# Performance work log

Hardware: AMD Instinct MI355X
Metric: run time of the kernel (lower is better)

Reference implementation:

```python
"""One inference step of a 4-layer hybrid recurrent decoder trunk with parallel head groups.

Every layer: x <- x + W_out [HGRN2 | RG-LRU | GLA | Mamba-2 SSD](RMSNorm(x) W_in); one final RMSNorm.
The same weights serve a prompt group (fresh sequences, zero initial state, positions 0..SEQ-1)
and a sample group (running sequences carrying recurrent / conv state for PAST_LEN earlier tokens).

Inputs
  x_prompt          (BATCH, SEQ, D_MODEL)
  x_sample          (DEC_BATCH, DEC_SEQ, D_MODEL)
  state_hgrn        (DEPTH, DEC_BATCH, HG_HEADS, HG_DK, HG_DV)          HGRN2 matrix state
  state_rglru       (DEPTH, DEC_BATCH, BRANCH)                          RG-LRU hidden vector
  state_rglru_conv  (DEPTH, DEC_BATCH, CONV_W - 1, BRANCH)              last 3 pre-conv rows
  state_gla         (DEPTH, DEC_BATCH, GLA_HEADS, GLA_DK, GLA_DV)       GLA matrix state
  state_ssd         (DEPTH, DEC_BATCH, SSD_HEADS, SSD_HEADDIM, SSD_DSTATE)
  state_ssd_conv    (DEPTH, DEC_BATCH, CONV_W - 1, SSD_CONV_DIM)        last 3 pre-conv x/B/C rows
  weights stacked over DEPTH (see setup_inputs), rms_final (D_MODEL,)
Output tuple
  (y_prompt (BATCH, SEQ, D_MODEL), y_sample (DEC_BATCH, DEC_SEQ, D_MODEL),
   new_hgrn_p, new_rglru_p, new_rglru_conv_p, new_gla_p, new_ssd_p, new_ssd_conv_p,   leading (DEPTH, BATCH)
   new_hgrn_s, new_rglru_s, new_rglru_conv_s, new_gla_s, new_ssd_s, new_ssd_conv_s)   leading (DEPTH, DEC_BATCH)
  each new state has the layout of the matching state_* input.
"""
import math
import jax
import jax.numpy as jnp
from jax import lax
import numpy as np

D_MODEL = 2048
BATCH = 4
SEQ = 2048
DEPTH = 4
DEC_BATCH = 128
DEC_SEQ = 1

D_MIX = 2 * D_MODEL
BRANCH = D_MIX // 4
CONV_W = 4
EPS = 1e-6
TINY = 1e-30

HG_HEADS = 8
HG_DK = 128
HG_DV = BRANCH // HG_HEADS
HG_FDIM = HG_HEADS * HG_DK
HG_CHUNK = 16

RG_BLOCKS = 8
RG_BW = BRANCH // RG_BLOCKS
RG_C = 8.0

GLA_HEADS = 4
GLA_KDIM = BRANCH // 2
GLA_DK = GLA_KDIM // GLA_HEADS
GLA_DV = BRANCH // GLA_HEADS
GLA_RANK = 16
GLA_TAU = 16.0
GLA_CHUNK = 16

SSD_HEADDIM = 64
SSD_HEADS = BRANCH // SSD_HEADDIM
SSD_GROUPS = 2
SSD_DSTATE = 128
SSD_CONV_DIM = BRANCH + 2 * SSD_GROUPS * SSD_DSTATE
SSD_CHUNK = 64

IN_SIZES = (HG_FDIM, HG_FDIM, BRANCH, BRANCH,
            BRANCH, BRANCH,
            GLA_KDIM, GLA_KDIM, BRANCH, BRANCH, GLA_RANK,
            BRANCH, SSD_CONV_DIM, SSD_HEADS)
N_IN = sum(IN_SIZES)
IN_SPLIT_POINTS = tuple(int(v) for v in np.cumsum(IN_SIZES)[:-1])


def rmsnorm(x, w):
    xf = x.astype(jnp.float32)
    y = xf * lax.rsqrt(jnp.mean(xf * xf, axis=-1, keepdims=True) + EPS)
    return (y * w.astype(jnp.float32)).astype(x.dtype)


def group_rmsnorm(x, w, groups):
    shp = x.shape
    xg = x.astype(jnp.float32).reshape(shp[:-1] + (groups, shp[-1] // groups))
    xg = xg * lax.rsqrt(jnp.mean(xg * xg, axis=-1, keepdims=True) + EPS)
    return xg.reshape(shp) * w.astype(jnp.float32)


def pad_time(a, t_pad):
    extra = t_pad - a.shape[1]
    if extra == 0:
        return a
    widths = [(0, 0)] * a.ndim
    widths[1] = (0, extra)
    return jnp.pad(a, widths)


def causal_conv(x, buf, w, b):
    seq = x.shape[1]
    xc = jnp.concatenate([buf.astype(x.dtype), x], axis=1)
    y = xc[:, 0:seq] * w[0]
    for j in range(1, CONV_W):
        y = y + xc[:, j:j + seq] * w[j]
    return y + b, xc[:, seq:]


def chunked_gated_linear_attention(q, k, v, log_f, s0, chunk):
    '''Per-token causal recurrence S_t = diag(f_t) S_{t-1} + k_t v_t^T, o_t = S_t^T q_t,
    evaluated in blocks of `chunk` positions. q,k,log_f: (B,T,H,K); v: (B,T,H,V); s0: (B,H,K,V).'''
    bsz, seq, nh, dk = q.shape
    dv = v.shape[-1]
    c = min(chunk, seq)
    n = -(-seq // c)
    t_pad = n * c
    q, k, v, log_f = (pad_time(a, t_pad) for a in (q, k, v, log_f))
    rs = lambda a: a.reshape(bsz, n, c, nh, a.shape[-1])
    q, k, v, log_f = rs(q), rs(k), rs(v), rs(log_f)
    b = jnp.cumsum(log_f, axis=2)
    b_last = b[:, :, -1:]
    b_ref = b[:, :, c // 2:c // 2 + 1]
    q_rel = q * jnp.exp(b - b_ref)
    k_rel = k * jnp.exp(b_ref - b)
    q_in = q * jnp.exp(b)
    k_end = k * jnp.exp(b_last - b)
    causal = jnp.tril(jnp.ones((c, c), dtype=bool))
    scores = jnp.einsum('bnthk,bnshk->bnhts', q_rel, k_rel)
    scores = jnp.where(causal, scores, 0.0)
    o_intra = jnp.einsum('bnhts,bnshv->bnthv', scores, v)
    decay = jnp.exp(b_last[:, :, 0])

    def step(s, inp):
        qc, kc, vc, dc = inp
        o = jnp.einsum('bthk,bhkv->bthv', qc, s)
        s = dc[..., None] * s + jnp.einsum('bshk,bshv->bhkv', kc, vc)
        return s, o

    xs = tuple(jnp.moveaxis(a, 1, 0) for a in (q_in, k_end, v, decay))
    s_fin, o_inter = lax.scan(step, s0.astype(jnp.float32), xs)
    o = o_intra + jnp.moveaxis(o_inter, 0, 1)
    return o.reshape(bsz, t_pad, nh, dv)[:, :seq], s_fin


def ssd_chunked(x, dt, a_head, b_in, c_in, d_skip, s0, chunk):
    '''Mamba-2 SSD: S_t = exp(dt_t A) S_{t-1} + dt_t x_t B_t^T, y_t = S_t C_t + D x_t.
    x: (B,T,H,P); dt: (B,T,H); b_in,c_in: (B,T,G,N); s0: (B,H,P,N).'''
    bsz, seq, nh, hp = x.shape
    ng, ds = b_in.shape[2], b_in.shape[3]
    r = nh // ng
    c = min(chunk, seq)
    n = -(-seq // c)
    t_pad = n * c
    x, dt, b_in, c_in = (pad_time(a, t_pad) for a in (x, dt, b_in, c_in))
    xr = x.reshape(bsz, n, c, ng, r, hp)
    dtr = dt.reshape(bsz, n, c, ng, r)
    br = b_in.reshape(bsz, n, c, ng, ds)
    cr = c_in.reshape(bsz, n, c, ng, ds)
    cum = jnp.cumsum(dtr * a_head.reshape(ng, r), axis=2)
    xdt = xr * dtr[..., None]
    causal = jnp.tril(jnp.ones((c, c), dtype=bool))[None, None, :, :, None, None]
    seg = cum[:, :, :, None] - cum[:, :, None, :]
    lmat = jnp.where(causal, jnp.exp(jnp.where(causal, seg, 0.0)), 0.0)
    cb = jnp.einsum('bctgd,bcsgd->bcgts', cr, br)
    y_intra = jnp.einsum('bcgts,bctsgr,bcsgrp->bctgrp', cb, lmat, xdt)
    dec_in = jnp.exp(cum)
    w_end = jnp.exp(cum[:, :, -1:] - cum)
    dec_chunk = jnp.exp(cum[:, :, -1])

    def step(s, inp):
        cc, di, bc, wc, xc, dc = inp
        y = jnp.einsum('btgd,btgr,bgrpd->btgrp', cc, di, s)
        s = dc[..., None, None] * s + jnp.einsum('bsgd,bsgr,bsgrp->bgrpd', bc, wc, xc)
        return s, y

    s_init = s0.astype(jnp.float32).reshape(bsz, ng, r, hp, ds)
    xs = tuple(jnp.moveaxis(a, 1, 0) for a in (cr, dec_in, br, w_end, xdt, dec_chunk))
    s_fin, y_inter = lax.scan(step, s_init, xs)
    y = y_intra + jnp.moveaxis(y_inter, 0, 1) + xr * d_skip.reshape(ng, r)[..., None]
    return y.reshape(bsz, t_pad, nh, hp)[:, :seq], s_fin.reshape(bsz, nh, hp, ds)


def _linear_combine(e1, e2):
    a1, b1 = e1
    a2, b2 = e2
    return a1 * a2, a2 * b1 + b2


def rg_lru(x, h0, w_r, b_r, w_i, b_i, lam):
    '''Griffin RG-LRU: h_t = a_t h_{t-1} + sqrt(1 - a_t^2) (i_t x_t), a_t = sigmoid(lam)^(c r_t).'''
    bsz, seq, width = x.shape
    xb = x.reshape(bsz, seq, RG_BLOCKS, RG_BW)
    r = jax.nn.sigmoid(jnp.einsum('btni,nij->btnj', xb, w_r) + b_r).reshape(bsz, seq, width)
    i = jax.nn.sigmoid(jnp.einsum('btni,nij->btnj', xb, w_i) + b_i).reshape(bsz, seq, width)
    log_a = -RG_C * r * jax.nn.softplus(-lam.astype(jnp.float32))
    a = jnp.exp(log_a)
    u = jnp.sqrt(jnp.maximum(-jnp.expm1(2.0 * log_a), 0.0)) * (i * x)
    u = u.at[:, 0].add(a[:, 0] * h0.astype(jnp.float32))
    _, h = lax.associative_scan(_linear_combine, (a, u), axis=1)
    return h, h[:, -1]


def hybrid_layer(x, s_hg, s_rg, s_rgc, s_gla, s_ssd, s_ssdc, lb,
                 rms_w, w_in, hg_norm, rg_conv_w, rg_conv_b, rg_w_r, rg_b_r,
                 rg_w_i, rg_b_i, rg_lambda, gla_w_up, gla_b_up, gla_norm,
                 ssd_conv_w, ssd_conv_b, ssd_dt_bias, ssd_a_log, ssd_d, ssd_norm, w_out):
    bsz, seq, _ = x.shape
    silu = jax.nn.silu
    heads = lambda a, nh: a.reshape(bsz, seq, nh, a.shape[-1] // nh)
    h = rmsnorm(x, rms_w)
    proj = jnp.einsum('btd,de->bte', h, w_in).astype(jnp.float32)
    (hg_q, hg_f, hg_i, hg_g, rg_x, rg_g, gl_q, gl_k, gl_v, gl_g, gl_a,
     ss_z, ss_xbc, ss_dt) = jnp.split(proj, IN_SPLIT_POINTS, axis=-1)

    lb = lb.astype(jnp.float32)
    f_gate = lb + (1.0 - lb) * jax.nn.sigmoid(hg_f)
    log_f = jnp.log(jnp.maximum(f_gate, TINY))
    k_hg = (1.0 - lb) * jax.nn.sigmoid(-hg_f)
    o_hg, s_hg_new = chunked_gated_linear_attention(
        heads(silu(hg_q), HG_HEADS), heads(k_hg, HG_HEADS), heads(hg_i, HG_HEADS),
        heads(log_f, HG_HEADS), s_hg, HG_CHUNK)
    y_hg = group_rmsnorm(o_hg.reshape(bsz, seq, BRANCH), hg_norm, HG_HEADS) * silu(hg_g)

    rg_xc, s_rgc_new = causal_conv(rg_x, s_rgc, rg_conv_w, rg_conv_b)
    h_rg, s_rg_new = rg_lru(rg_xc, s_rg, rg_w_r, rg_b_r, rg_w_i, rg_b_i, rg_lambda)
    y_rg = h_rg * silu(rg_g)

    log_a = jax.nn.log_sigmoid(jnp.einsum('btr,rk->btk', gl_a, gla_w_up) + gla_b_up) / GLA_TAU
    o_gl, s_gla_new = chunked_gated_linear_attention(
        heads(gl_q * GLA_DK ** -0.5, GLA_HEADS), heads(gl_k, GLA_HEADS), heads(gl_v, GLA_HEADS),
        heads(log_a, GLA_HEADS), s_gla, GLA_CHUNK)
    y_gl = group_rmsnorm(o_gl.reshape(bsz, seq, BRANCH), gla_norm, GLA_HEADS) * silu(gl_g)

    xbc, s_ssdc_new = causal_conv(ss_xbc, s_ssdc, ssd_conv_w, ssd_conv_b)
    xbc = silu(xbc)
    ss_x, ss_b, ss_c = jnp.split(xbc, (BRANCH, BRANCH + SSD_GROUPS * SSD_DSTATE), axis=-1)
    dt = jax.nn.softplus(ss_dt + ssd_dt_bias)
    a_head = -jnp.exp(ssd_a_log.astype(jnp.float32))
    y_ss, s_ssd_new = ssd_chunked(heads(ss_x, SSD_HEADS), dt, a_head, heads(ss_b, SSD_GROUPS),
                                  heads(ss_c, SSD_GROUPS), ssd_d, s_ssd, SSD_CHUNK)
    y_ss = group_rmsnorm(y_ss.reshape(bsz, seq, BRANCH) * silu(ss_z), ssd_norm, SSD_GROUPS)

    mix = jnp.concatenate([y_hg, y_rg, y_gl, y_ss], axis=-1).astype(w_out.dtype)
    x = x + jnp.einsum('bte,ed->btd', mix, w_out).astype(x.dtype)
    return x, (s_hg_new, s_rg_new, s_rgc_new, s_gla_new, s_ssd_new, s_ssdc_new)


def run_trunk(x, st_hg, st_rg, st_rgc, st_gla, st_ssd, st_ssdc, lb_all, layer_weights, rms_final):
    new = ([], [], [], [], [], [])
    for l in range(DEPTH):
        x, states = hybrid_layer(x, st_hg[l], st_rg[l], st_rgc[l], st_gla[l], st_ssd[l], st_ssdc[l],
                                 lb_all[l], *(w[l] for w in layer_weights))
        for lst, s in zip(new, states):
            lst.append(s)
    y = rmsnorm(x, rms_final)
    return y, tuple(jnp.stack(lst) for lst in new)


def setup_inputs(seed: int = 0) -> dict:
    key = jax.random.key(seed)
    ks = list(jax.random.split(key, 40))
    f32 = jnp.float32
    nrm = lambda shape, scale: scale * jax.random.normal(ks.pop(), shape, f32)
    x_prompt = nrm((BATCH, SEQ, D_MODEL), 1.0)
    x_sample = nrm((DEC_BATCH, DEC_SEQ, D_MODEL), 1.0)
    state_hgrn = nrm((DEPTH, DEC_BATCH, HG_HEADS, HG_DK, HG_DV), 0.5)
    state_rglru = nrm((DEPTH, DEC_BATCH, BRANCH), 0.5)
    state_rglru_conv = nrm((DEPTH, DEC_BATCH, CONV_W - 1, BRANCH), 1.0)
    state_gla = nrm((DEPTH, DEC_BATCH, GLA_HEADS, GLA_DK, GLA_DV), 0.5)
    state_ssd = nrm((DEPTH, DEC_BATCH, SSD_HEADS, SSD_HEADDIM, SSD_DSTATE), 0.1)
    state_ssd_conv = nrm((DEPTH, DEC_BATCH, CONV_W - 1, SSD_CONV_DIM), 1.0)
    rms_in = 1.0 + nrm((DEPTH, D_MODEL), 0.02)
    w_in = nrm((DEPTH, D_MODEL, N_IN), D_MODEL ** -0.5)
    hgrn_lower_bounds = 1.0 + nrm((DEPTH, HG_FDIM), 0.1)
    hgrn_norm = 1.0 + nrm((DEPTH, BRANCH), 0.02)
    rglru_conv_w = nrm((DEPTH, CONV_W, BRANCH), CONV_W ** -0.5)
    rglru_conv_b = nrm((DEPTH, BRANCH), 0.01)
    rglru_w_r = nrm((DEPTH, RG_BLOCKS, RG_BW, RG_BW), RG_BW ** -0.5)
    rglru_b_r = nrm((DEPTH, RG_BLOCKS, RG_BW), 0.01)
    rglru_w_i = nrm((DEPTH, RG_BLOCKS, RG_BW, RG_BW), RG_BW ** -0.5)
    rglru_b_i = nrm((DEPTH, RG_BLOCKS, RG_BW), 0.01)
    u = jax.random.uniform(ks.pop(), (DEPTH, BRANCH), f32, 0.9, 0.999)
    a_base = u ** (1.0 / RG_C)
    rglru_lambda = jnp.log(a_base) - jnp.log1p(-a_base)
    gla_w_up = nrm((DEPTH, GLA_RANK, GLA_KDIM), GLA_RANK ** -0.5)
    gla_b_up = nrm((DEPTH, GLA_KDIM), 0.01)
    gla_norm = 1.0 + nrm((DEPTH, BRANCH), 0.02)
    ssd_conv_w = nrm((DEPTH, CONV_W, SSD_CONV_DIM), CONV_W ** -0.5)
    ssd_conv_b = nrm((DEPTH, SSD_CONV_DIM), 0.01)
    dt0 = jnp.exp(jax.random.uniform(ks.pop(), (DEPTH, SSD_HEADS), f32, math.log(1e-3), math.log(1e-1)))
    ssd_dt_bias = dt0 + jnp.log(-jnp.expm1(-dt0))
    ssd_a_log = jnp.log(jax.random.uniform(ks.pop(), (DEPTH, SSD_HEADS), f32, 1.0, 16.0))
    ssd_d = 1.0 + nrm((DEPTH, SSD_HEADS), 0.01)
    ssd_norm = 1.0 + nrm((DEPTH, BRANCH), 0.02)
    w_out = nrm((DEPTH, D_MIX, D_MODEL), D_MIX ** -0.5)
    rms_final = 1.0 + nrm((D_MODEL,), 0.02)
    return {'x_prompt': x_prompt, 'x_sample': x_sample,
            'state_hgrn': state_hgrn, 'state_rglru': state_rglru, 'state_rglru_conv': state_rglru_conv,
            'state_gla': state_gla, 'state_ssd': state_ssd, 'state_ssd_conv': state_ssd_conv,
            'rms_in': rms_in, 'w_in': w_in, 'hgrn_lower_bounds': hgrn_lower_bounds, 'hgrn_norm': hgrn_norm,
            'rglru_conv_w': rglru_conv_w, 'rglru_conv_b': rglru_conv_b,
            'rglru_w_r': rglru_w_r, 'rglru_b_r': rglru_b_r, 'rglru_w_i': rglru_w_i, 'rglru_b_i': rglru_b_i,
            'rglru_lambda': rglru_lambda, 'gla_w_up': gla_w_up, 'gla_b_up': gla_b_up, 'gla_norm': gla_norm,
            'ssd_conv_w': ssd_conv_w, 'ssd_conv_b': ssd_conv_b, 'ssd_dt_bias': ssd_dt_bias,
            'ssd_a_log': ssd_a_log, 'ssd_d': ssd_d, 'ssd_norm': ssd_norm, 'w_out': w_out,
            'rms_final': rms_final}


def reference(x_prompt, x_sample, state_hgrn, state_rglru, state_rglru_conv, state_gla,
              state_ssd, state_ssd_conv, rms_in, w_in, hgrn_lower_bounds, hgrn_norm,
              rglru_conv_w, rglru_conv_b, rglru_w_r, rglru_b_r, rglru_w_i, rglru_b_i,
              rglru_lambda, gla_w_up, gla_b_up, gla_norm, ssd_conv_w, ssd_conv_b,
              ssd_dt_bias, ssd_a_log, ssd_d, ssd_norm, w_out, rms_final):
    p = jax.nn.softmax(hgrn_lower_bounds.astype(jnp.float32), axis=0)
    lb_all = jnp.cumsum(p, axis=0) - p[0:1]
    layer_weights = (rms_in, w_in, hgrn_norm, rglru_conv_w, rglru_conv_b, rglru_w_r, rglru_b_r,
                     rglru_w_i, rglru_b_i, rglru_lambda, gla_w_up, gla_b_up, gla_norm,
                     ssd_conv_w, ssd_conv_b, ssd_dt_bias, ssd_a_log, ssd_d, ssd_norm, w_out)
    zeros = lambda s: jnp.zeros((DEPTH, BATCH) + s.shape[2:], jnp.float32)
    y_prompt, (p_hg, p_rg, p_rgc, p_gla, p_ssd, p_ssdc) = run_trunk(
        x_prompt, zeros(state_hgrn), zeros(state_rglru), zeros(state_rglru_conv), zeros(state_gla),
        zeros(state_ssd), zeros(state_ssd_conv), lb_all, layer_weights, rms_final)
    y_sample, (s_hg, s_rg, s_rgc, s_gla, s_ssd, s_ssdc) = run_trunk(
        x_sample, state_hgrn, state_rglru, state_rglru_conv, state_gla, state_ssd, state_ssd_conv,
        lb_all, layer_weights, rms_final)
    return (y_prompt, y_sample, p_hg, p_rg, p_rgc, p_gla, p_ssd, p_ssdc,
            s_hg, s_rg, s_rgc, s_gla, s_ssd, s_ssdc)
```

## Files before the change

kernel.hip:

```cpp
#include <hip/hip_runtime.h>
#include <cstdio>
#include <cstdint>

#ifndef MK_ONE_LAUNCH
#define MK_ONE_LAUNCH 1
#endif

#ifndef PROBE_LONG_REP
#define PROBE_LONG_REP 1
#endif
#ifndef PROBE_RG_REP
#define PROBE_RG_REP PROBE_LONG_REP
#endif
#ifndef PROBE_G1_NOEPI
#define PROBE_G1_NOEPI 0
#endif
#ifndef PROBE_G2
#define PROBE_G2 0
#endif
#ifndef PROBE_G1
#define PROBE_G1 1
#endif
#define LAS __attribute__((address_space(3)))
#define DI __device__ __forceinline__

constexpr int D_MODEL = 2048, NB = 4, SEQ = 2048, DEPTH = 4, DEC = 128;
constexpr int BRANCH = 1024, D_MIX = 4096;
constexpr int TP = NB * SEQ;
constexpr int TT = TP + DEC;
constexpr int M_PAD = 8448;
constexpr int N_IN = 11808;
constexpr int LDP = 12544;
constexpr int N_MAIN = 12288;
constexpr int PST = 128 * LDP;
constexpr float EPS = 1e-6f, TINY = 1e-30f;
constexpr int C_HGQ = 0, C_HGF = 1024, C_HGI = 2048, C_HGG = 3072, C_RGX = 4096, C_RGG = 5120, C_GLQ = 6144, C_GLK = 6656, C_GLV = 7168, C_GLG = 8192,
              C_GLF = 9216, C_SSZ = 9728, C_XBC = 10752, C_DT = 12288;
constexpr int SRC_GLA = 9216, SRC_SSZ = 9232, SRC_DT = 11792;
enum { I_XP = 0, I_XS, I_SHG, I_SRG, I_SRGC, I_SGLA, I_SSSD, I_SSSDC, I_RMS, I_WIN, I_LB, I_HGN, I_RCW, I_RCB, I_WR, I_BR, I_WI, I_BI, I_LAM,
       I_GWU, I_GBU, I_GLN, I_SCW, I_SCB, I_DTB, I_ALOG, I_SD, I_SSN, I_WOUT, I_RMSF, N_INPUTS };
constexpr size_t O_YP = 0, O_YS = (size_t)TP * D_MODEL, O_HG_P = O_YS + (size_t)DEC * D_MODEL,
    O_RG_P = O_HG_P + (size_t)DEPTH * NB * 131072, O_RGC_P = O_RG_P + (size_t)DEPTH * NB * 1024, O_GLA_P = O_RGC_P + (size_t)DEPTH * NB * 3072,
    O_SSD_P = O_GLA_P + (size_t)DEPTH * NB * 131072, O_SSDC_P = O_SSD_P + (size_t)DEPTH * NB * 131072, O_HG_S = O_SSDC_P + (size_t)DEPTH * NB * 4608,
    O_RG_S = O_HG_S + (size_t)DEPTH * DEC * 131072, O_RGC_S = O_RG_S + (size_t)DEPTH * DEC * 1024, O_GLA_S = O_RGC_S + (size_t)DEPTH * DEC * 3072,
    O_SSD_S = O_GLA_S + (size_t)DEPTH * DEC * 131072, O_SSDC_S = O_SSD_S + (size_t)DEPTH * DEC * 131072, O_END = O_SSDC_S + (size_t)DEPTH * DEC * 4608;
constexpr size_t MiB = 1u << 20;
constexpr size_t WS_CTL = 0, CTL_ZERO_BYTES = 2 * MiB, WS_LB = 2 * MiB, WS_WIN = 3 * MiB, WS_WOUT = 199 * MiB, WS_XB = 263 * MiB, WS_PROJ = 296 * MiB,
    WS_DTB = 492 * MiB, WS_MIX = 493 * MiB, WS_PROJS = 559 * MiB, WS_XBCS = 584 * MiB, WS_END = 608 * MiB;
static_assert(WS_WIN + (size_t)DEPTH * LDP * D_MODEL * 2 <= WS_WOUT && WS_WOUT + (size_t)DEPTH * D_MODEL * D_MIX * 2 <= WS_XB && WS_XB + (size_t)M_PAD * D_MODEL * 2 <= WS_PROJ &&
              WS_PROJ + (size_t)TP * LDP * 2 <= WS_DTB && WS_DTB + (size_t)TP * 16 * 4 <= WS_MIX &&
              WS_MIX + (size_t)M_PAD * D_MIX * 2 <= WS_PROJS && WS_PROJS + (size_t)4 * DEC * LDP * 4 <= WS_XBCS && WS_XBCS + (size_t)TP * 1536 * 2 <= WS_END, "ws map");
constexpr int CW_BAR = 4096, CW_QCTR = 16384, CW_XPRE = 24576  , CW_STATS = 32768, CW_ROWSQ = 262144;
static_assert(CW_STATS + DEPTH * TP * 6 <= CW_ROWSQ && (size_t)(CW_ROWSQ + (DEPTH + 1) * M_PAD) * 4 <= CTL_ZERO_BYTES, "ctl map");
constexpr int LDS_BYTES = 147456, MISC_OFF = LDS_BYTES - 256;
constexpr int NPHASE = 2 + 4 * DEPTH;

typedef unsigned short bf16_t;
typedef short bf16x8 __attribute__((ext_vector_type(8)));
typedef float f32x4 __attribute__((ext_vector_type(4)));
typedef float f32x2 __attribute__((ext_vector_type(2)));
typedef float f32x16 __attribute__((ext_vector_type(16)));
typedef unsigned u32x4 __attribute__((ext_vector_type(4)));
typedef unsigned u32x2 __attribute__((ext_vector_type(2)));
typedef __bf16 bf16v2 __attribute__((ext_vector_type(2)));

DI unsigned pk2(float lo, float hi) { const f32x2 v = {lo, hi}; return __builtin_bit_cast(unsigned, __builtin_convertvector(v, bf16v2)); }
DI unsigned f2bf(float f) { return pk2(f, 0.f) & 0xffffu; }
DI float bflo(unsigned u) { return __builtin_bit_cast(float, u << 16); }
DI float bfhi(unsigned u) { return __builtin_bit_cast(float, u & 0xffff0000u); }
DI float bf1(bf16_t u) { return __builtin_bit_cast(float, (unsigned)u << 16); }
DI float ex2(float x) { return __builtin_amdgcn_exp2f(x); }
DI float lg2(float x) { return __builtin_amdgcn_logf(x); }
DI float rcp(float x) { return __builtin_amdgcn_rcpf(x); }
constexpr float LOG2E = 1.4426950408889634f, LN2 = 0.6931471805599453f;
DI float fexp(float x) { return ex2(x * LOG2E); }
DI float flog(float x) { return lg2(x) * LN2; }
DI float sigm(float x) { return rcp(1.0f + fexp(-x)); }
DI float silu(float x) { return x * sigm(x); }
DI float sigm_fast(float x) { return sigm(x); }
DI float silu_fast(float x) { return silu(x); }
DI float log1p_pos(float e) { const float a = e * (1.0f - e * (0.5f - e * (0.33333334f - 0.25f * e))), b = flog(1.0f + e); return e < 0.03f ? a : b; }
DI float softplus(float x) { return fmaxf(x, 0.f) + log1p_pos(fexp(-fabsf(x))); }
DI float neg_expm1(float x) { const float a = -x * (1.0f + 0.5f * x * (1.0f + 0.33333334f * x * (1.0f + 0.25f * x * (1.0f + 0.2f * x)))), b = 1.0f - fexp(x); return fabsf(x) < 0.25f ? a : b; }
DI float row_rstd(const float* rowsq, int row) { return __builtin_amdgcn_rsqf(rowsq[row] * (1.0f / D_MODEL) + EPS); }
DI float clampf(float x, float lo, float hi) { return fminf(fmaxf(x, lo), hi); }
DI float shx(float v, int mask, int lane) { return __builtin_bit_cast(float, __builtin_amdgcn_ds_bpermute((lane ^ mask) << 2, __builtin_bit_cast(int, v))); }
DI float shup(float v, int o, int lane) { return __builtin_bit_cast(float, __builtin_amdgcn_ds_bpermute((lane >= o ? lane - o : lane) << 2, __builtin_bit_cast(int, v))); }
DI float wave_sum(float v, int lane) {
#pragma unroll
    for (int o = 1; o < 64; o <<= 1) v += shx(v, o, lane);
    return v;
}

struct Params { const float* in[N_INPUTS]; float* out; unsigned char* ws; int ph_lo, ph_hi; };
static_assert(sizeof(Params) == N_INPUTS * 8 + 8 + 8 + 8, "no padding holes in Params");
typedef const __attribute__((address_space(4))) Params* KP;
DI KP get_params() { auto kp = __builtin_amdgcn_kernarg_segment_ptr(); asm volatile("" : "+s"(kp)); return (KP)kp; }
DI int get_tid(int wv) { int ln; asm volatile("v_mbcnt_lo_u32_b32 %0, -1, 0\n\tv_mbcnt_hi_u32_b32 %0, -1, %0" : "=v"(ln)); return (wv << 6) | ln; }

#define XB_TMO      128
#define XB_XCNT(j)  (256  + 64 * (j))
#define XB_XSUB(j)  (1280 + 64 * (j))
#define XB_XGEN(j)  (2304 + 64 * (j))
#define XB_TOP      3328
#define XB_TOPGEN   3392
#define XCD_BAR_WORDS 3456
#define XB_SPIN_CAP (1u << 20)
DI unsigned xb_ld(unsigned* p)              { return __hip_atomic_load(p, __ATOMIC_RELAXED, __HIP_MEMORY_SCOPE_AGENT); }
DI unsigned xb_add(unsigned* p, unsigned v) { return __hip_atomic_fetch_add(p, v, __ATOMIC_RELAXED, __HIP_MEMORY_SCOPE_AGENT); }
DI unsigned xb_xcc_id() { return (unsigned)__builtin_amdgcn_s_getreg((3 << 11) | 20) & 0xFu; }
#define XB_SPIN(cond, bar) do { unsigned _sp = 0; while (cond) { __builtin_amdgcn_s_sleep(1); \
    if ((++_sp & 255u) == 0u) { if (xb_ld(&(bar)[XB_TMO])) break; if (_sp > XB_SPIN_CAP) { atomicAdd(&(bar)[XB_TMO], 1u); break; } } } } while (0)
struct XcdBarrier { unsigned* bar; unsigned x; volatile LAS unsigned* st; };
DI XcdBarrier xcd_barrier_post(unsigned* bar, volatile LAS unsigned* st, int tid) {
    XcdBarrier b; b.bar = bar; b.x = xb_xcc_id(); b.st = st;
    if (tid == 0) (void)xb_add(&bar[XB_XCNT(b.x)], 1u);
    return b;
}
DI void xcd_barrier_complete(unsigned* bar, unsigned x, unsigned& nloc, unsigned& nx) {
    const unsigned G = gridDim.x * gridDim.y * gridDim.z;
    unsigned sum, cnt, mine, sp = 0u;
    for (;;) {
        sum = 0u; cnt = 0u; mine = 0u;
#pragma unroll
        for (unsigned j = 0; j < 16; ++j) { const unsigned c = xb_ld(&bar[XB_XCNT(j)]); sum += c; cnt += (c > 0u) ? 1u : 0u; mine = (j == x) ? c : mine; }
        if (sum == G) break;
        __builtin_amdgcn_s_sleep(1);
        if ((++sp & 255u) == 0u) { if (xb_ld(&bar[XB_TMO])) break; if (sp > XB_SPIN_CAP) { atomicAdd(&bar[XB_TMO], 1u); break; } }
    }
    nloc = mine > 0u ? mine : 1u; nx = cnt > 0u ? cnt : 1u;
}
DI void xcd_barrier(const XcdBarrier& b, int wv) {
    asm volatile("s_waitcnt vmcnt(0)" ::: "memory");
    __syncthreads();
    if (get_tid(wv) == 0) {
        unsigned* bar = b.bar;
        __builtin_amdgcn_s_waitcnt(0);
        unsigned nloc = b.st[0], nx = b.st[1];
        if (nloc == 0u) { xcd_barrier_complete(bar, b.x, nloc, nx); b.st[0] = nloc; b.st[1] = nx; }
        const unsigned old = xb_add(&bar[XB_XSUB(b.x)], 1u);
        const unsigned gen = old / nloc;
        if (old + 1u == (gen + 1u) * nloc) {
            __builtin_amdgcn_fence(__ATOMIC_RELEASE, "agent");
            asm volatile("s_waitcnt vmcnt(0)" ::: "memory");
            const unsigned og = xb_add(&bar[XB_TOP], 1u);
            const unsigned tg = og / nx;
            if (og + 1u == (tg + 1u) * nx) xb_add(&bar[XB_TOPGEN], 1u);
            else XB_SPIN(xb_ld(&bar[XB_TOPGEN]) == tg, bar);
            __builtin_amdgcn_fence(__ATOMIC_ACQUIRE, "agent");
            xb_add(&bar[XB_XGEN(b.x)], 1u);
            asm volatile("s_waitcnt vmcnt(0)" ::: "memory");
        } else {
            XB_SPIN(xb_ld(&bar[XB_XGEN(b.x)]) == gen, bar);
            __builtin_amdgcn_fence(__ATOMIC_ACQUIRE, "agent");
            asm volatile("s_waitcnt vmcnt(0)" ::: "memory");
        }
    }
    __syncthreads();
}

namespace pg8 {
constexpr int BM = 256, BK = 64, HALF = 128, HTB = HALF * BK * 2, STAGE_BYTES = 8 * HTB, NXCD = 8, WGM = 8;
DI int lds_byte(int r, int c) { const int st = (r >> 4) * 2 + (c >> 5), rr = r & 15, cc = c & 31, ob = rr * 64 + cc * 2; return st * 1024 + (ob ^ (((ob >> 9) & 1) << 5)); }
DI void stage_rc(int b, int& R, int& C) { const int st = b / 1024, sb = b % 1024, swz = sb ^ (((sb >> 9) & 1) << 5); R = (st >> 1) * 16 + swz / 64; C = (st & 1) * 32 + (swz % 64) / 2; }
DI int perm32(int rho) { const int n = rho >> 4, i = rho & 15; return 8 * (i >> 2) + 4 * n + (i & 3); }
struct Unit { int pm, pn; };
struct Gemm { const bf16_t* A; const bf16_t* Bt; int M, N, K, lda, ldb; };
struct StaticOrder {
    int nM, nN, nwg, G, c, rep = 1;
    DI void init(int M, int N, int G_, int c_) { nM = M / BM; nN = N / BM; nwg = nM * nN; G = G_; c = c_; }
    DI bool next(int i, Unit& u) const {
        const long L = (long)(i / rep) * G + c; if (L >= nwg) return false;
        int wgid = (int)L; { const int q = nwg / NXCD, r = nwg % NXCD, xcd = wgid % NXCD, off = wgid / NXCD; wgid = (xcd < r ? xcd * (q + 1) : r * (q + 1) + (xcd - r) * q) + off; }
        const int nig = WGM * nN, gid = wgid / nig, fm = gid * WGM, gsz = (nM - fm) < WGM ? (nM - fm) : WGM;
        u.pm = fm + ((wgid % nig) % gsz); u.pn = (wgid % nig) / gsz; return true;
    }
    DI void a_ready(const Unit&) const {}
    DI void done(const Unit&) const {}
};
struct EpiProj {
    static constexpr bool PERM = true, TWICE = PROBE_G1_NOEPI != 0;
    bf16_t* P; const float* lb; const float* hgn; const float* gln; const float* bup; const float* rsq;
    template <int MODE>
    DI void body(const f32x4 (&acc)[2][2][4][2], bf16_t* prow, const float* vec, float scale, const float (&rs)[2][4]) const {
        f32x4 cv[2][2];
#pragma unroll
        for (int bj = 0; bj < 2; ++bj) { cv[bj][0] = (f32x4){1.f, 1.f, 1.f, 1.f}; cv[bj][1] = cv[bj][0];
            if constexpr (MODE >= 2) { cv[bj][0] = *(const f32x4*)(vec + bj * HALF); cv[bj][1] = *(const f32x4*)(vec + bj * HALF + 4); } }
#pragma unroll
        for (int bj = 0; bj < 2; ++bj) {
            const f32x4 c0 = cv[bj][0], c1 = cv[bj][1];
#pragma unroll
            for (int ai = 0; ai < 2; ++ai)
#pragma unroll
                for (int m = 0; m < 4; ++m) {
                    f32x4 a = acc[ai][bj][m][0] * rs[ai][m], b = acc[ai][bj][m][1] * rs[ai][m];
                    if constexpr (MODE == 0) { a = a * scale; b = b * scale; }
                    else if constexpr (MODE == 1) { a = (f32x4){silu(a.x), silu(a.y), silu(a.z), silu(a.w)}; b = (f32x4){silu(b.x), silu(b.y), silu(b.z), silu(b.w)}; }
                    else if constexpr (MODE == 2) { a = (f32x4){silu(a.x), silu(a.y), silu(a.z), silu(a.w)} * c0; b = (f32x4){silu(b.x), silu(b.y), silu(b.z), silu(b.w)} * c1; }
                    else if constexpr (MODE == 3) {
#define LOGF(x, l) flog(fmaxf((l) + (1.0f - (l)) * sigm(x), TINY))
                        a = (f32x4){LOGF(a.x, c0.x), LOGF(a.y, c0.y), LOGF(a.z, c0.z), LOGF(a.w, c0.w)}; b = (f32x4){LOGF(b.x, c1.x), LOGF(b.y, c1.y), LOGF(b.z, c1.z), LOGF(b.w, c1.w)};
#undef LOGF
                    } else {
#define LSIG(x, bb) (-0.0625f * (fmaxf(-((x) + (bb)), 0.f) + flog(1.0f + fexp(-fabsf((x) + (bb))))))
                        a = (f32x4){LSIG(a.x, c0.x), LSIG(a.y, c0.y), LSIG(a.z, c0.z), LSIG(a.w, c0.w)}; b = (f32x4){LSIG(b.x, c1.x), LSIG(b.y, c1.y), LSIG(b.z, c1.z), LSIG(b.w, c1.w)};
#undef LSIG
                    }
                    u32x4 w4; w4.x = pk2(a.x, a.y); w4.y = pk2(a.z, a.w); w4.z = pk2(b.x, b.y); w4.w = pk2(b.z, b.w);
                    *(u32x4*)(prow + (size_t)(ai * HALF + m * 16) * LDP + bj * HALF) = w4;
                }
        }
    }
    DI void operator()(const f32x4 (&acc)[2][2][4][2], const Unit& u, int wr, int wc, int fr, int fq) const {
        const int col = u.pn * BM + wc * 32 + 8 * fq;
        bf16_t* prow = P + (size_t)(u.pm * BM + wr * 64 + fr) * LDP + col;
        float rs[2][4];
#pragma unroll
        for (int ai = 0; ai < 2; ++ai)
#pragma unroll
            for (int m = 0; m < 4; ++m) rs[ai][m] = rsq[u.pm * BM + wr * 64 + fr + ai * HALF + m * 16];
#pragma unroll
        for (int ai = 0; ai < 2; ++ai)
#pragma unroll
            for (int m = 0; m < 4; ++m) rs[ai][m] = __builtin_amdgcn_rsqf(rs[ai][m] * (1.0f / D_MODEL) + EPS);
        const int pn = u.pn;
        if (pn < 4) body<1>(acc, prow, nullptr, 1.f, rs);
        else if (pn < 8) body<3>(acc, prow, lb + (col - C_HGF), 1.f, rs);
        else if (pn < 12) body<0>(acc, prow, nullptr, 1.f, rs);
        else if (pn < 16) body<2>(acc, prow, hgn + (col - C_HGG), 1.f, rs);
        else if (pn < 20) body<0>(acc, prow, nullptr, 1.f, rs);
        else if (pn < 24) body<1>(acc, prow, nullptr, 1.f, rs);
        else if (pn < 26) body<0>(acc, prow, nullptr, 0.08838834764831845f, rs);
        else if (pn < 32) body<0>(acc, prow, nullptr, 1.f, rs);
        else if (pn < 36) body<2>(acc, prow, gln + (col - C_GLG), 1.f, rs);
        else if (pn < 38) body<4>(acc, prow, bup + (col - C_GLF), 1.f, rs);
        else if (pn < 42) body<1>(acc, prow, nullptr, 1.f, rs);
        else body<0>(acc, prow, nullptr, 1.f, rs);
    }
};
struct EpiSample {
    static constexpr bool PERM = false, TWICE = false;
    float* PS;
    DI void operator()(const f32x4 (&acc)[2][2][4][2], const Unit& u, int wr, int wc, int fr, int fq) const {
        const int row0 = wr * 64 + fr, col0 = u.pn * BM + wc * 32 + 4 * fq;
#pragma unroll
        for (int m = 0; m < 4; ++m) { float* op = PS + (size_t)(row0 + m * 16) * LDP + col0;
#pragma unroll
            for (int bj = 0; bj < 2; ++bj)
#pragma unroll
                for (int n = 0; n < 2; ++n) *(f32x4*)(op + bj * HALF + n * 16) = acc[0][bj][m][n]; }
    }
};
struct EpiResid {
    static constexpr bool PERM = true, TWICE = false;
    bf16_t* xb; float* rsq_next;
    DI void operator()(const f32x4 (&acc)[2][2][4][2], const Unit& u, int wr, int wc, int fr, int fq) const {
        const int row0 = u.pm * BM + wr * 64 + fr, col0 = u.pn * BM + wc * 32 + 8 * fq;
#pragma unroll
        for (int ai = 0; ai < 2; ++ai) {
            u32x4 ob[4][2];
#pragma unroll
            for (int m = 0; m < 4; ++m)
#pragma unroll
                for (int bj = 0; bj < 2; ++bj) ob[m][bj] = *(const u32x4*)(xb + (size_t)(row0 + ai * HALF + m * 16) * D_MODEL + col0 + bj * HALF);
#pragma unroll
            for (int m = 0; m < 4; ++m) { const int row = row0 + ai * HALF + m * 16; bf16_t* xp = xb + (size_t)row * D_MODEL + col0; float ss = 0.f;
#pragma unroll
                for (int bj = 0; bj < 2; ++bj) { const u32x4 o = ob[m][bj]; const f32x4 a = acc[ai][bj][m][0], b = acc[ai][bj][m][1];
                    const float x0 = bflo(o.x) + a.x, x1 = bfhi(o.x) + a.y, x2 = bflo(o.y) + a.z, x3 = bfhi(o.y) + a.w, x4 = bflo(o.z) + b.x, x5 = bfhi(o.z) + b.y, x6 = bflo(o.w) + b.z, x7 = bfhi(o.w) + b.w;
                    ss += ((x0 * x0 + x1 * x1) + (x2 * x2 + x3 * x3)) + ((x4 * x4 + x5 * x5) + (x6 * x6 + x7 * x7));
                    u32x4 n4; n4.x = pk2(x0, x1); n4.y = pk2(x2, x3); n4.z = pk2(x4, x5); n4.w = pk2(x6, x7); *(u32x4*)(xp + bj * HALF) = n4; }
                const int lane = fq * 16 + fr; ss += shx(ss, 16, lane); ss += shx(ss, 32, lane);
                if (fq == 0) atomicAdd(rsq_next + row, ss); }
        }
    }
};
struct OneUnit {
    int pm, pn, have;
    DI bool next(int i, Unit& u) const { if (i != 0 || !have) return false; u.pm = pm; u.pn = pn; return true; }
    DI void a_ready(const Unit&) const {}
    DI void done(const Unit&) const {}
};
template <class Epi, class Sched>
DI void gemm_phase(LAS unsigned char* lds, const Gemm g, const Sched& S, const Epi& E, int wv) {
    const int tid = get_tid(wv), wid = wv, lane = tid & 63, wr = wid >> 2, wc = wid & 3, fr = lane & 15, fq = lane >> 4;
    const int K = g.K, nt = K / BK;
    unsigned voffA[2], voffB[2];
#pragma unroll
    for (int i = 0; i < 2; ++i) { int R, C; stage_rc(tid * 16 + i * 8192, R, C); const int Rb = Epi::PERM ? ((R & ~31) + perm32(R & 31)) : R;
        voffA[i] = (unsigned)(R * g.lda + C) * 2u; voffB[i] = (unsigned)(Rb * g.ldb + C) * 2u; }
    const size_t kstep = (size_t)(BK * 2);
    const size_t hstepA = (size_t)HALF * g.lda * 2, hstepB = (size_t)HALF * g.ldb * 2;
    const size_t tstepA = 2 * hstepA, tstepB = 2 * hstepB;
    const unsigned ldsw = (unsigned)wid * 1024u;
    const int aoff = lds_byte(wr * 64 + fr, fq * 8), boff = lds_byte(wc * 32 + fr, fq * 8);
#define PG8_SA(b, h) (((b) * 2 + (h)) * HTB)
#define PG8_SB(b, h) ((4 + (b) * 2 + (h)) * HTB)
#define PG8_STAGE(bufoff, gbase, voff) do { _Pragma("unroll") for (int _i = 0; _i < 2; ++_i) \
        __builtin_amdgcn_global_load_lds((const unsigned*)((const char*)(gbase) + (voff)[_i]), (LAS unsigned*)(lds + (bufoff) + ldsw + _i * 8192), 16, 0, 0); } while (0)
#define PG8_LDA(dst, b, h) do { _Pragma("unroll") for (int m = 0; m < 4; ++m) _Pragma("unroll") for (int k = 0; k < 2; ++k) dst[m][k] = *(const LAS bf16x8*)(lds + PG8_SA(b, h) + aoff + m * 2048 + k * 1024); } while (0)
#define PG8_LDB(dst, b, h) do { _Pragma("unroll") for (int n = 0; n < 2; ++n) _Pragma("unroll") for (int k = 0; k < 2; ++k) dst[n][k] = *(const LAS bf16x8*)(lds + PG8_SB(b, h) + boff + n * 2048 + k * 1024); } while (0)
#define PG8_MMA(ai, bj, At, Bt) do { __builtin_amdgcn_s_setprio(1); _Pragma("unroll") for (int m = 0; m < 4; ++m) _Pragma("unroll") for (int n = 0; n < 2; ++n) _Pragma("unroll") for (int k = 0; k < 2; ++k) \
        acc[ai][bj][m][n] = __builtin_amdgcn_mfma_f32_16x16x32_bf16(Bt[n][k], At[m][k], acc[ai][bj][m][n], 0, 0, 0); __builtin_amdgcn_s_setprio(0); } while (0)
#define PG8_WAIT_V(n) asm volatile("s_waitcnt vmcnt(" #n ")" ::: "memory")
#define PG8_WAIT_L(n) asm volatile("s_waitcnt lgkmcnt(" #n ")" ::: "memory")
#define PG8_BAR __builtin_amdgcn_s_barrier()
#define PG8_SCHED __builtin_amdgcn_sched_barrier(0)
    Unit cur, nxt; int ui = 0;
    if (!S.next(0, cur)) return;
    f32x4 acc[2][2][4][2];
#pragma unroll
    for (int a = 0; a < 2; ++a)
#pragma unroll
        for (int b = 0; b < 2; ++b)
#pragma unroll
            for (int m = 0; m < 4; ++m)
#pragma unroll
                for (int n = 0; n < 2; ++n) acc[a][b][m][n] = (f32x4){0.f, 0.f, 0.f, 0.f};
    bf16x8 At[4][2], B0[2][2], B1[2][2];
    const char* cA = (const char*)g.A + (size_t)cur.pm * tstepA; const char* cB = (const char*)g.Bt + (size_t)cur.pn * tstepB;
    S.a_ready(cur);
    PG8_STAGE(PG8_SB(0, 0), cB, voffB); PG8_STAGE(PG8_SA(0, 0), cA, voffA); PG8_STAGE(PG8_SB(0, 1), cB + hstepB, voffB); PG8_STAGE(PG8_SA(0, 1), cA + hstepA, voffA);
    if (wr == 1) PG8_BAR;
    PG8_WAIT_V(4); PG8_BAR;
    PG8_STAGE(PG8_SB(1, 0), cB + kstep, voffB); PG8_STAGE(PG8_SA(1, 0), cA + kstep, voffA); PG8_STAGE(PG8_SB(1, 1), cB + hstepB + kstep, voffB);
    PG8_WAIT_V(6); PG8_BAR;
    for (;;) {
        const bool has_next = S.next(ui + 1, nxt);
        const char* nA = has_next ? (const char*)g.A + (size_t)nxt.pm * tstepA : cA; const char* nB = has_next ? (const char*)g.Bt + (size_t)nxt.pn * tstepB : cB;
        for (int t = 0; t < nt; t += 2) {
            const bool last = (t == nt - 2);
            const char* a1 = cA + (size_t)(t + 1) * kstep;
            const char* a2 = last ? nA : cA + (size_t)(t + 2) * kstep; const char* b2 = last ? nB : cB + (size_t)(t + 2) * kstep;
            const char* a3 = a2 + kstep; const char* b3 = b2 + kstep;
            if (last && has_next) S.a_ready(nxt);
            PG8_LDB(B0, 0, 0); PG8_SCHED; PG8_LDA(At, 0, 0); PG8_STAGE(PG8_SA(1, 1), a1 + hstepA, voffA);
            PG8_WAIT_L(8); PG8_BAR; PG8_WAIT_L(0); PG8_MMA(0, 0, At, B0); PG8_BAR; PG8_SCHED;
            PG8_LDB(B1, 0, 1); PG8_STAGE(PG8_SB(0, 0), b2, voffB);
            PG8_BAR; PG8_WAIT_L(0); PG8_MMA(0, 1, At, B1); PG8_BAR;
            PG8_LDA(At, 0, 1); PG8_STAGE(PG8_SA(0, 0), a2, voffA);
            PG8_BAR; PG8_WAIT_L(0); PG8_MMA(1, 0, At, B0); PG8_BAR; PG8_SCHED;
            PG8_STAGE(PG8_SB(0, 1), b2 + hstepB, voffB);
            PG8_WAIT_V(6); PG8_BAR; PG8_MMA(1, 1, At, B1); PG8_BAR;
            PG8_LDB(B0, 1, 0); PG8_SCHED; PG8_LDA(At, 1, 0); PG8_STAGE(PG8_SA(0, 1), a2 + hstepA, voffA);
            PG8_WAIT_L(8); PG8_BAR; PG8_WAIT_L(0); PG8_MMA(0, 0, At, B0); PG8_BAR; PG8_SCHED;
            PG8_LDB(B1, 1, 1); PG8_STAGE(PG8_SB(1, 0), b3, voffB);
            PG8_BAR; PG8_WAIT_L(0); PG8_MMA(0, 1, At, B1); PG8_BAR;
            PG8_LDA(At, 1, 1); PG8_STAGE(PG8_SA(1, 0), a3, voffA);
            PG8_BAR; PG8_WAIT_L(0); PG8_MMA(1, 0, At, B0); PG8_BAR; PG8_SCHED;
            PG8_STAGE(PG8_SB(1, 1), b3 + hstepB, voffB);
            PG8_WAIT_V(6); PG8_BAR; PG8_MMA(1, 1, At, B1); PG8_BAR;
        }
        E(acc, cur, wr, wc, fr, fq);
        if constexpr (Epi::TWICE) {
#pragma unroll
            for (int a = 0; a < 2; ++a)
#pragma unroll
                for (int b = 0; b < 2; ++b) asm volatile("" : "+v"(acc[a][b][0][0]), "+v"(acc[a][b][0][1]), "+v"(acc[a][b][1][0]), "+v"(acc[a][b][1][1]), "+v"(acc[a][b][2][0]), "+v"(acc[a][b][2][1]), "+v"(acc[a][b][3][0]), "+v"(acc[a][b][3][1]) :: "memory");
            E(acc, cur, wr, wc, fr, fq); }
        S.done(cur);
        if (!has_next) break;
#pragma unroll
        for (int a = 0; a < 2; ++a)
#pragma unroll
            for (int b = 0; b < 2; ++b)
#pragma unroll
                for (int m = 0; m < 4; ++m)
#pragma unroll
                    for (int n = 0; n < 2; ++n) acc[a][b][m][n] = (f32x4){0.f, 0.f, 0.f, 0.f};
        cur = nxt; cA = nA; cB = nB; ++ui;
    }
    PG8_WAIT_V(0);
    if (wr == 0) PG8_BAR;
    PG8_BAR;
#undef PG8_SA
#undef PG8_SB
#undef PG8_STAGE
#undef PG8_LDA
#undef PG8_LDB
#undef PG8_MMA
#undef PG8_WAIT_V
#undef PG8_WAIT_L
#undef PG8_BAR
#undef PG8_SCHED
}
}

struct Ctx {
    KP kp; const float* const __attribute__((address_space(4)))* in; float* out; unsigned char* ws;
    LAS unsigned char* lds;
    int tid, lane, wave, G, wg;
    float* lb; bf16_t* win; bf16_t* wout; bf16_t* xb; bf16_t* proj; float* projs; float* dtb; bf16_t* mix; bf16_t* xbcs; float* rowsq; unsigned* ctl;
};
DI Ctx make_ctx(int wv) {
    extern __shared__ __attribute__((aligned(16))) unsigned char lds_raw[];
    Ctx c; c.kp = get_params(); c.in = c.kp->in; c.out = c.kp->out; c.ws = c.kp->ws;
    c.lds = (LAS unsigned char*)lds_raw;
    asm volatile("" : "+s"(wv));
    int wg = blockIdx.x; asm volatile("" : "+s"(wg));
    c.tid = get_tid(wv); c.lane = c.tid & 63; c.wave = wv; c.G = gridDim.x; c.wg = wg;
    unsigned char* ws = c.ws;
    c.ctl = (unsigned*)(ws + WS_CTL); c.lb = (float*)(ws + WS_LB); c.win = (bf16_t*)(ws + WS_WIN); c.wout = (bf16_t*)(ws + WS_WOUT); c.xb = (bf16_t*)(ws + WS_XB);
    c.proj = (bf16_t*)(ws + WS_PROJ); c.projs = (float*)(ws + WS_PROJS); c.dtb = (float*)(ws + WS_DTB); c.mix = (bf16_t*)(ws + WS_MIX); c.xbcs = (bf16_t*)(ws + WS_XBCS); c.rowsq = (float*)(c.ctl + CW_ROWSQ);
    return c;
}

DI void p0_transpose_item(const float* W, int ldw, int k0, int n0, bf16_t* WT, int K, int drow0, LAS float* scr, int lane, const float* ksc) {
    float t[32];
#pragma unroll
    for (int i = 0; i < 32; ++i) t[i] = W[(size_t)(k0 + 2 * i + (lane >> 5)) * ldw + n0 + (lane & 31)];
#pragma unroll
    for (int i = 0; i < 32; ++i) scr[(2 * i + (lane >> 5)) * 33 + (lane & 31)] = t[i];
    const int c = lane & 7;
    f32x4 s0 = (f32x4){1.f, 1.f, 1.f, 1.f}, s1 = s0;
    if (ksc) { s0 = *(const f32x4*)(ksc + k0 + 8 * c); s1 = *(const f32x4*)(ksc + k0 + 8 * c + 4); }
    asm volatile("s_waitcnt lgkmcnt(0)" ::: "memory");
#pragma unroll
    for (int j = 0; j < 4; ++j) { const int n = (lane >> 3) + 8 * j; const LAS float* s = scr + (8 * c) * 33 + n;
        u32x4 o; o.x = pk2(s[0 * 33] * s0.x, s[1 * 33] * s0.y); o.y = pk2(s[2 * 33] * s0.z, s[3 * 33] * s0.w); o.z = pk2(s[4 * 33] * s1.x, s[5 * 33] * s1.y); o.w = pk2(s[6 * 33] * s1.z, s[7 * 33] * s1.w);
        *(u32x4*)(WT + (size_t)(drow0 + n) * K + k0 + 8 * c) = o; }
    asm volatile("s_waitcnt lgkmcnt(0)" ::: "memory");
}
DI void phase_prologue(int wv) {
    const Ctx c = make_ctx(wv);
    LAS float* scr = (LAS float*)(c.lds + c.wave * 16384);
    const int gw = c.wg * 8 + c.wave, NGW = c.G * 8;
    constexpr int NB1 = SRC_GLA / 32, NB2 = (SRC_DT - SRC_SSZ) / 32;
    constexpr int I_A = (D_MODEL / 64) * NB1, I_B = (D_MODEL / 64) * NB2, I_O = (D_MIX / 64) * (D_MODEL / 32), I_L = I_A + I_B + I_O;
    for (int it = gw; it < DEPTH * I_L; it += NGW) {
        const int l = it / I_L; int r = it % I_L;
        const float* win = c.in[I_WIN] + (size_t)l * D_MODEL * N_IN; bf16_t* wt = c.win + (size_t)l * LDP * D_MODEL; const float* rmsw = c.in[I_RMS] + (size_t)l * D_MODEL;
        if (r < I_A) { const int kb = r / NB1, nb = r % NB1; p0_transpose_item(win, N_IN, 64 * kb, 32 * nb, wt, D_MODEL, 32 * nb, scr, c.lane, rmsw); }
        else if (r < I_A + I_B) { r -= I_A; const int kb = r / NB2, nb = r % NB2; p0_transpose_item(win, N_IN, 64 * kb, SRC_SSZ + 32 * nb, wt, D_MODEL, C_SSZ + 32 * nb, scr, c.lane, rmsw); }
        else { r -= I_A + I_B; const int kb = r / (D_MODEL / 32), nb = r % (D_MODEL / 32);
            p0_transpose_item(c.in[I_WOUT] + (size_t)l * D_MIX * D_MODEL, D_MODEL, 64 * kb, 32 * nb, c.wout + (size_t)l * D_MODEL * D_MIX, D_MIX, 32 * nb, scr, c.lane, nullptr); }
    }
    const int gt = c.wg * 512 + c.tid, NGT = c.G * 512;
    for (int it = gw; it < DEPTH * 32 * 8; it += NGW) {
        const int l = it >> 8, kb = (it >> 3) & 31, nb = it & 7, k = kb * 64 + c.lane;
        const float* wr = c.in[I_WIN] + ((size_t)l * D_MODEL + k) * N_IN + SRC_GLA; const float* up = c.in[I_GWU] + (size_t)l * 16 * 512 + nb * 64;
        const f32x4 a0 = *(const f32x4*)wr, a1 = *(const f32x4*)(wr + 4), a2 = *(const f32x4*)(wr + 8), a3 = *(const f32x4*)(wr + 12);
        const float rk = c.in[I_RMS][(size_t)l * D_MODEL + k];
        bf16_t* dst = c.win + ((size_t)l * LDP + C_GLF + nb * 64) * D_MODEL + k;
#pragma unroll 4
        for (int n = 0; n < 64; ++n) {
            const float s = a0.x * up[n] + a0.y * up[512 + n] + a0.z * up[1024 + n] + a0.w * up[1536 + n] + a1.x * up[2048 + n] + a1.y * up[2560 + n] + a1.z * up[3072 + n] + a1.w * up[3584 + n]
                          + a2.x * up[4096 + n] + a2.y * up[4608 + n] + a2.z * up[5120 + n] + a2.w * up[5632 + n] + a3.x * up[6144 + n] + a3.y * up[6656 + n] + a3.z * up[7168 + n] + a3.w * up[7680 + n];
            dst[(size_t)n * D_MODEL] = (bf16_t)f2bf(s * rk); }
    }
    for (int i = gt; i < DEPTH * 16 * D_MODEL; i += NGT) {
        const int l = i / (16 * D_MODEL), e = i % (16 * D_MODEL), n = e / D_MODEL, k = e % D_MODEL;
        c.win[((size_t)l * LDP + C_DT + n) * D_MODEL + k] = (bf16_t)f2bf(c.in[I_WIN][((size_t)l * D_MODEL + k) * N_IN + SRC_DT + n] * c.in[I_RMS][(size_t)l * D_MODEL + k]);
    }
    constexpr int PADW = (LDP - C_DT - 16) * D_MODEL * 2 / 16;
    for (int i = gt; i < DEPTH * PADW; i += NGT) { const int l = i / PADW, r = i % PADW;
        ((u32x4*)(c.win + ((size_t)l * LDP + C_DT + 16) * D_MODEL))[r] = (u32x4){0u, 0u, 0u, 0u}; }
    constexpr int PADX = (M_PAD - TT) * D_MODEL * 2 / 16;
    for (int i = gt; i < PADX; i += NGT) ((u32x4*)(c.xb + (size_t)TT * D_MODEL))[i] = (u32x4){0u, 0u, 0u, 0u};
    for (int r = gw; r < TT; r += NGW) {
        const f32x4* x4 = (const f32x4*)(r < TP ? c.in[I_XP] + (size_t)r * D_MODEL : c.in[I_XS] + (size_t)(r - TP) * D_MODEL);
        u32x2* o = (u32x2*)(c.xb + (size_t)r * D_MODEL); float s = 0.f;
#pragma unroll
        for (int j = 0; j < 8; ++j) { const f32x4 v = x4[c.lane + 64 * j]; s += (v.x * v.x + v.y * v.y) + (v.z * v.z + v.w * v.w); u32x2 p; p.x = pk2(v.x, v.y); p.y = pk2(v.z, v.w); o[c.lane + 64 * j] = p; }
        s = wave_sum(s, c.lane);
        if (c.lane == 0) c.rowsq[r] = s;
    }
    for (int i = gt; i < 1024; i += NGT) {
        const float* p = c.in[I_LB];
        const float a0 = p[i], a1 = p[1024 + i], a2 = p[2048 + i], a3 = p[3072 + i];
        const float mx = fmaxf(fmaxf(a0, a1), fmaxf(a2, a3));
        const float e0 = expf(a0 - mx), e1 = expf(a1 - mx), e2 = expf(a2 - mx), e3 = expf(a3 - mx);
        const float inv = 1.0f / (e0 + e1 + e2 + e3);
        c.lb[i] = 0.f; c.lb[1024 + i] = e1 * inv; c.lb[2048 + i] = (e1 + e2) * inv; c.lb[3072 + i] = (e1 + e2 + e3) * inv;
    }
}

DI void phase_final_norm(int wv) {
    const Ctx c = make_ctx(wv);
    const int gw = c.wg * 8 + c.wave, NGW = c.G * 8;
    const f32x4* w4 = (const f32x4*)c.in[I_RMSF];
    for (int r = gw; r < TT; r += NGW) {
        const u32x2* x2 = (const u32x2*)(c.xb + (size_t)r * D_MODEL);
        const float rstd = row_rstd(c.rowsq + DEPTH * M_PAD, r);
        f32x4* o = (f32x4*)(c.out + O_YP + (size_t)r * D_MODEL);
#pragma unroll
        for (int j = 0; j < 8; ++j) { const u32x2 p = x2[c.lane + 64 * j]; const f32x4 w = w4[c.lane + 64 * j];
            o[c.lane + 64 * j] = (f32x4){bflo(p.x) * rstd * w.x, bfhi(p.x) * rstd * w.y, bflo(p.y) * rstd * w.z, bfhi(p.y) * rstd * w.w}; }
    }
}

DI float ps4(const float* p) { return (p[0] + p[PST]) + (p[2 * PST] + p[3 * PST]); }
DI float conv1(const float* prow, float rs, int col, int ch, int nch, const float* cw, const float* cb, const float* buf) {
    return cb[ch] + cw[ch] * buf[ch] + cw[nch + ch] * buf[nch + ch] + cw[2 * nch + ch] * buf[2 * nch + ch] + cw[3 * nch + ch] * (ps4(prow + col + ch) * rs);
}
constexpr int SM_Q = 0, SM_K = 1024, SM_F = 2048, SM_V = 3072, SM_O = 4096, SM_WS = 5120, SM_PART = 5376;
DI void sample_item(const Ctx& c, int l, int s, int type) {
    LAS float* sm = (LAS float*)c.lds;
    LAS float* QS = sm + SM_Q; LAS float* KS = sm + SM_K; LAS float* FS = sm + SM_F; LAS float* VS = sm + SM_V; LAS float* OS_ = sm + SM_O; LAS float* WSUM = sm + SM_WS;
    const int tid = get_tid(c.wave), lane = tid & 63, w = c.wave;
    const float* pr = c.projs + (size_t)s * LDP; const float rs = row_rstd(c.rowsq + (size_t)l * M_PAD, TP + s);
    __syncthreads();
    if (type == 0) {
#pragma unroll
        for (int e = 0; e < 2; ++e) { const int ch = 2 * tid + e; const float qraw = (ps4(pr + C_HGQ + ch) * rs), fraw = (ps4(pr + C_HGF + ch) * rs), lbv = c.lb[(size_t)l * 1024 + ch];
            QS[ch] = silu(qraw); FS[ch] = fmaxf(lbv + (1.0f - lbv) * sigm(fraw), TINY); KS[ch] = (1.0f - lbv) * sigm(-fraw); VS[ch] = (ps4(pr + C_HGI + ch) * rs); }
    } else if (type == 1) {
#pragma unroll
        for (int e = 0; e < 2; ++e) { const int ch = 2 * tid + e; VS[ch] = (ps4(pr + C_GLV + ch) * rs);
            if (tid < 256) { QS[ch] = (ps4(pr + C_GLQ + ch) * rs) * 0.08838834764831845f; KS[ch] = (ps4(pr + C_GLK + ch) * rs);
                const float z = (ps4(pr + C_GLF + ch) * rs) + c.in[I_GBU][(size_t)l * 512 + ch]; FS[ch] = fexp(-softplus(-z) * (1.0f / 16.0f)); } }
    } else {
        const float* scw = c.in[I_SCW] + (size_t)l * 4 * 1536; const float* scb = c.in[I_SCB] + (size_t)l * 1536;
        const float* sbuf = c.in[I_SSSDC] + ((size_t)l * DEC + s) * 3 * 1536;
#pragma unroll
        for (int e = 0; e < 2; ++e) { const int ch = 2 * tid + e; VS[ch] = silu(conv1(pr, rs, C_XBC, ch, 1536, scw, scb, sbuf)); }
        if (tid < 256) { KS[tid] = silu(conv1(pr, rs, C_XBC, 1024 + tid, 1536, scw, scb, sbuf)); QS[tid] = silu(conv1(pr, rs, C_XBC, 1280 + tid, 1536, scw, scb, sbuf)); }
        if (tid < 16) { const float dt = softplus((ps4(pr + C_DT + tid) * rs) + c.in[I_DTB][l * 16 + tid]); FS[tid] = dt; FS[16 + tid] = fexp(-dt * expf(c.in[I_ALOG][l * 16 + tid])); }
    }
    __syncthreads();
    if (type < 2) {
        const int h = type == 0 ? w : (w >> 1), RS = type == 0 ? 128 : 256, voff = type == 0 ? 0 : 128 * (w & 1);
        const size_t sb = type == 0 ? (((size_t)l * DEC + s) * 8 + h) * 16384 : (((size_t)l * DEC + s) * 4 + h) * 32768;
        const float* s0 = (type == 0 ? c.in[I_SHG] : c.in[I_SGLA]) + sb; float* so = c.out + (type == 0 ? O_HG_S : O_GLA_S) + sb;
        const int vq = lane & 31, kh = lane >> 5, vb = (type == 0 ? h * 128 : h * 256 + voff) + 4 * vq, qb = h * 128;
        const f32x4 vv = *(const LAS f32x4*)(VS + vb); f32x4 o4 = (f32x4){0.f, 0.f, 0.f, 0.f};
        const int eo = kh * RS + voff + 4 * vq;
#pragma unroll 2
        for (int k8 = 0; k8 < 64; k8 += 8) {
            f32x4 st[8];
#pragma unroll
            for (int u = 0; u < 8; ++u) st[u] = *(const f32x4*)(s0 + (size_t)(2 * (k8 + u)) * RS + eo);
#pragma unroll
            for (int u = 0; u < 8; ++u) { const int k = 2 * (k8 + u) + kh; const float fk = FS[qb + k], kk = KS[qb + k], qk = QS[qb + k];
                st[u] = st[u] * fk + vv * kk; o4 += st[u] * qk; *(f32x4*)(so + (size_t)(2 * (k8 + u)) * RS + eo) = st[u]; }
        }
        o4.x += shx(o4.x, 32, lane); o4.y += shx(o4.y, 32, lane); o4.z += shx(o4.z, 32, lane); o4.w += shx(o4.w, 32, lane);
        if (kh == 0) *(LAS f32x4*)(OS_ + vb) = o4;
    } else {
        LAS float* PART = sm + SM_PART + w * 2304;
        const int nq = lane & 31, ph = lane >> 5, g = w >> 2;
        const f32x4 B4 = *(const LAS f32x4*)(KS + g * 128 + 4 * nq), C4 = *(const LAS f32x4*)(QS + g * 128 + 4 * nq);
#pragma unroll 1
        for (int hx = 0; hx < 2; ++hx) { const int h = 2 * w + hx;
            const size_t sb = (((size_t)l * DEC + s) * 16 + h) * 8192;
            const float* s0 = c.in[I_SSSD] + sb; float* so = c.out + O_SSD_S + sb;
            const float dt = FS[h], dA = FS[16 + h];
            const int eo = ph * 128 + 4 * nq;
#pragma unroll 2
            for (int p8 = 0; p8 < 32; p8 += 8) {
                f32x4 st[8];
#pragma unroll
                for (int u = 0; u < 8; ++u) st[u] = *(const f32x4*)(s0 + (size_t)(2 * (p8 + u)) * 128 + eo);
#pragma unroll
                for (int u = 0; u < 8; ++u) { const int p = 2 * (p8 + u) + ph; const float xv = VS[h * 64 + p] * dt;
                    st[u] = st[u] * dA + B4 * xv; *(f32x4*)(so + (size_t)(2 * (p8 + u)) * 128 + eo) = st[u];
                    PART[p * 36 + nq] = (st[u].x * C4.x + st[u].y * C4.y) + (st[u].z * C4.z + st[u].w * C4.w); }
            }
            asm volatile("s_waitcnt lgkmcnt(0)" ::: "memory");
            { float o = 0.f;
#pragma unroll
              for (int q = 0; q < 8; ++q) { const f32x4 t = *(const LAS f32x4*)(PART + lane * 36 + 4 * q); o += (t.x + t.y) + (t.z + t.w); }
              const float x = VS[h * 64 + lane], z = (ps4(pr + C_SSZ + h * 64 + lane) * rs);
              OS_[h * 64 + lane] = (o + c.in[I_SD][l * 16 + h] * x) * silu(z); }
            asm volatile("s_waitcnt lgkmcnt(0)" ::: "memory");
        }
    }
    __syncthreads();
    { const f32x2 o2 = *(const LAS f32x2*)(OS_ + 2 * tid);
      const float ssw = wave_sum(o2.x * o2.x + o2.y * o2.y, lane);
      if (lane == 0) WSUM[w] = ssw;
      __syncthreads();
      float ss, gsz; const float* nw; int mcol, gcol = 0;
      if (type == 0) { ss = WSUM[w]; gsz = 128.f; nw = c.in[I_HGN] + (size_t)l * 1024; mcol = 0; gcol = C_HGG; }
      else if (type == 1) { ss = WSUM[w & ~1] + WSUM[w | 1]; gsz = 256.f; nw = c.in[I_GLN] + (size_t)l * 1024; mcol = 2048; gcol = C_GLG; }
      else { const int b4 = w & ~3; ss = (WSUM[b4] + WSUM[b4 + 1]) + (WSUM[b4 + 2] + WSUM[b4 + 3]); gsz = 512.f; nw = c.in[I_SSN] + (size_t)l * 1024; mcol = 3072; }
      const float rstd = rsqrtf(ss / gsz + EPS);
      float y0 = o2.x * rstd * nw[2 * tid], y1 = o2.y * rstd * nw[2 * tid + 1];
      if (type < 2) { y0 *= silu((ps4(pr + gcol + 2 * tid) * rs)); y1 *= silu((ps4(pr + gcol + 2 * tid + 1) * rs)); }
      *(unsigned*)(c.mix + (size_t)(TP + s) * D_MIX + mcol + 2 * tid) = pk2(y0, y1); }
}

DI void lds_barrier() { asm volatile("s_waitcnt lgkmcnt(0)\n\ts_barrier" ::: "memory"); }
DI f32x16 mfma32(bf16x8 a, bf16x8 b, f32x16 c) { return __builtin_amdgcn_mfma_f32_32x32x16_bf16(a, b, c, 0, 0, 0); }
DI bf16x8 ldfrag(const LAS unsigned char* p) { return *(const LAS bf16x8*)p; }
DI int crow(int i, int hh) { return (i & 3) + 8 * (i >> 2) + 4 * hh; }
constexpr int L_QP = 0, L_KP = 17408, L_KPT = 34816, L_VT = 53248, L_VT2 = 71680, L_AM = 90112, L_TOT = 108544, L_E1 = 112640, L_E2 = 113152, L_CUM = 113664;
constexpr int SQ = 272, SV = 144;
#define ZERO16(x) do { _Pragma("unroll") for (int _i = 0; _i < 16; ++_i) (x)[_i] = 0.f; } while (0)

template <int TYPE>
DI void la_head_unit(const Ctx& c, int l, int b, int hu) {
    constexpr int DV = 128, NSW = DV / 32, OS = DV * 2 + 16, NC = DV / 8;
    LAS unsigned char* L = c.lds;
    const int tid = get_tid(c.wave), lane = tid & 63, w = c.wave;
    const int r = lane & 31, hh = lane >> 5;
    const int row0 = b * SEQ;
    const bf16_t* P = TYPE == 2 ? c.xbcs : c.proj;
    constexpr int LDR = TYPE == 2 ? 1536 : LDP;
    LAS float* TOT = (LAS float*)(L + L_TOT); LAS float* E1 = (LAS float*)(L + L_E1); LAS float* E2 = (LAS float*)(L + L_E2);
    int colQ, colK, colG, colV, colGate, colOut, sidx; const int grp = hu >> 2;
    if constexpr (TYPE == 0) { colQ = C_HGQ + hu * 128; colK = 0; colG = C_HGF + hu * 128; colV = C_HGI + hu * 128; colGate = C_HGG + hu * 128; colOut = hu * 128; sidx = 0; }
    else if constexpr (TYPE == 1) { const int hd = hu >> 1; colQ = C_GLQ + hd * 128; colK = C_GLK + hd * 128; colG = C_GLF + hd * 128; colV = C_GLV + hu * 128; colGate = C_GLG + hu * 128; colOut = 2048 + hu * 128; sidx = 2 + hd; }
    else { colK = 1024 + grp * 128; colQ = 1280 + grp * 128; colG = 0; colV = hu * 128; colGate = C_SSZ + hu * 128; colOut = 3072 + hu * 128; sidx = grp; }
    float Ah[2], Dh[2];
    if constexpr (TYPE == 2) {
#pragma unroll
        for (int e = 0; e < 2; ++e) { Ah[e] = -expf(c.in[I_ALOG][l * 16 + 2 * hu + e]); Dh[e] = c.in[I_SD][l * 16 + 2 * hu + e]; }
    }
    unsigned r0[8], r1[8], r2[8], r3[8]; float dtn = 0.f;
#define LOAD_CHUNK(tn) do { const bf16_t* pq_ = P + (size_t)(row0 + (tn) + 8 * w) * LDR + 2 * lane; \
        if constexpr (TYPE == 0) { _Pragma("unroll") for (int i = 0; i < 8; ++i) { r0[i] = *(const unsigned*)(pq_ + (size_t)i * LDR + colQ); r1[i] = *(const unsigned*)(pq_ + (size_t)i * LDR + colG); r2[i] = *(const unsigned*)(pq_ + (size_t)i * LDR + colV); } } \
        else if constexpr (TYPE == 1) { _Pragma("unroll") for (int i = 0; i < 8; ++i) { r0[i] = *(const unsigned*)(pq_ + (size_t)i * LDR + colQ); r1[i] = *(const unsigned*)(pq_ + (size_t)i * LDR + colK); \
                                                                                       r2[i] = *(const unsigned*)(pq_ + (size_t)i * LDR + colG); r3[i] = *(const unsigned*)(pq_ + (size_t)i * LDR + colV); } } \
        else { _Pragma("unroll") for (int i = 0; i < 8; ++i) { r0[i] = *(const unsigned*)(pq_ + (size_t)i * LDR + colQ); r1[i] = *(const unsigned*)(pq_ + (size_t)i * LDR + colK); r2[i] = *(const unsigned*)(pq_ + (size_t)i * LDR + colV); } \
            if (w < 2) dtn = c.dtb[(size_t)(row0 + (tn) + lane) * 16 + 2 * hu + w]; } } while (0)
    f32x16 S[4];
#pragma unroll
    for (int kt = 0; kt < 4; ++kt) ZERO16(S[kt]);
    float e2pa = 1.f, e2pb = 1.f;
    constexpr bool PF = true;
    if constexpr (PF) LOAD_CHUNK(0);
    for (int ck = -(SEQ / 64) * (PROBE_LONG_REP - 1); ck < SEQ / 64; ++ck) {
        if (PROBE_LONG_REP > 1 && ck == 0) { e2pa = 1.f; e2pb = 1.f;
#pragma unroll
            for (int kt = 0; kt < 4; ++kt) ZERO16(S[kt]); }
        const int t0 = (ck & (SEQ / 64 - 1)) * 64;
        LAS float* CUM = (LAS float*)(L + L_CUM + (ck & 1) * 1536);
        if constexpr (!PF) LOAD_CHUNK(t0);
        float qa[8], qb[8], ka[8], kb[8], ga[8], gb[8], xa[8], xb[8]; unsigned uv[8];
        if constexpr (TYPE == 0) {
            float ta = 0.f, tb = 0.f;
#pragma unroll
            for (int i = 0; i < 8; ++i) { qa[i] = bflo(r0[i]); qb[i] = bfhi(r0[i]); const float g0 = bflo(r1[i]), g1 = bfhi(r1[i]); uv[i] = r2[i];
                ka[i] = 1.0f - fexp(g0); kb[i] = 1.0f - fexp(g1); ta += g0; tb += g1; ga[i] = ta; gb[i] = tb; }
            *(LAS f32x2*)(TOT + w * 128 + 2 * lane) = (f32x2){ta, tb};
        } else if constexpr (TYPE == 1) {
            float ta = 0.f, tb = 0.f;
#pragma unroll
            for (int i = 0; i < 8; ++i) { qa[i] = bflo(r0[i]); qb[i] = bfhi(r0[i]); ka[i] = bflo(r1[i]); kb[i] = bfhi(r1[i]); ta += bflo(r2[i]); tb += bfhi(r2[i]); ga[i] = ta; gb[i] = tb; uv[i] = r3[i]; }
            *(LAS f32x2*)(TOT + w * 128 + 2 * lane) = (f32x2){ta, tb};
        } else {
#pragma unroll
            for (int i = 0; i < 8; ++i) { qa[i] = bflo(r0[i]); qb[i] = bfhi(r0[i]); ka[i] = bflo(r1[i]); kb[i] = bfhi(r1[i]); xa[i] = bflo(r2[i]); xb[i] = bfhi(r2[i]); }
            if (w < 2) {
                const float dt = dtn; float x = dt * (w == 0 ? Ah[0] : Ah[1]);
#pragma unroll
                for (int o = 1; o < 64; o <<= 1) { const float y = shup(x, o, lane); if (lane >= o) x += y; }
                CUM[w * 192 + lane] = x; CUM[w * 192 + 64 + lane] = fmaxf(dt, 1e-30f); CUM[w * 192 + 128 + lane] = fexp(x);
            }
        }
        lds_barrier();
        if constexpr (TYPE < 2) {
            float offa = 0.f, offb = 0.f, brefa = 0.f, brefb = 0.f, bla = 0.f, blb = 0.f;
#pragma unroll
            for (int g = 0; g < 8; ++g) { const f32x2 t = *(const LAS f32x2*)(TOT + g * 128 + 2 * lane);
                if (g < w) { offa += t.x; offb += t.y; }
                if (g < 4) { brefa += t.x; brefb += t.y; }
                bla += t.x; blb += t.y; }
#pragma unroll
            for (int i = 0; i < 8; ++i) { const float da = clampf(ga[i] + offa - brefa, -80.f, 80.f), db = clampf(gb[i] + offb - brefb, -80.f, 80.f);
                qa[i] *= fexp(da); ka[i] *= fexp(-da); qb[i] *= fexp(db); kb[i] *= fexp(-db); }
            if (w == 0) {
                const float e2a = fexp(bla - brefa), e2b = fexp(blb - brefb);
                *(LAS f32x2*)(E1 + 2 * lane) = (f32x2){fexp(brefa) * e2pa, fexp(brefb) * e2pb}; *(LAS f32x2*)(E2 + 2 * lane) = (f32x2){e2a, e2b}; e2pa = e2a; e2pb = e2b; }
        }
#pragma unroll
        for (int i = 0; i < 8; ++i) { *(LAS unsigned*)(L + L_QP + (8 * w + i) * SQ + 4 * lane) = pk2(qa[i], qb[i]); *(LAS unsigned*)(L + L_KP + (8 * w + i) * SQ + 4 * lane) = pk2(ka[i], kb[i]); }
        { u32x4 a, bq; a.x = pk2(ka[0], ka[1]); a.y = pk2(ka[2], ka[3]); a.z = pk2(ka[4], ka[5]); a.w = pk2(ka[6], ka[7]);
          bq.x = pk2(kb[0], kb[1]); bq.y = pk2(kb[2], kb[3]); bq.z = pk2(kb[4], kb[5]); bq.w = pk2(kb[6], kb[7]);
          *(LAS u32x4*)(L + L_KPT + (2 * lane) * SV + 16 * w) = a; *(LAS u32x4*)(L + L_KPT + (2 * lane + 1) * SV + 16 * w) = bq; }
        if constexpr (TYPE < 2) {
            u32x4 a, bq;
            a.x = (uv[0] & 0xffffu) | (uv[1] << 16); a.y = (uv[2] & 0xffffu) | (uv[3] << 16); a.z = (uv[4] & 0xffffu) | (uv[5] << 16); a.w = (uv[6] & 0xffffu) | (uv[7] << 16);
            bq.x = (uv[0] >> 16) | (uv[1] & 0xffff0000u); bq.y = (uv[2] >> 16) | (uv[3] & 0xffff0000u); bq.z = (uv[4] >> 16) | (uv[5] & 0xffff0000u); bq.w = (uv[6] >> 16) | (uv[7] & 0xffff0000u);
            *(LAS u32x4*)(L + L_VT + (2 * lane) * SV + 16 * w) = a; *(LAS u32x4*)(L + L_VT + (2 * lane + 1) * SV + 16 * w) = bq;
        } else {
            const int hs = lane >> 5;
            const LAS float* cm = CUM + hs * 192; const float cl = cm[63];
            float v1a[8], v1b[8], v2a[8], v2b[8];
#pragma unroll
            for (int j = 0; j < 8; ++j) { const int s = 8 * w + j; const float dt = cm[64 + s], wgt = fexp(fminf(cl - cm[s], 0.f));
                v1a[j] = dt * xa[j]; v1b[j] = dt * xb[j]; v2a[j] = v1a[j] * wgt; v2b[j] = v1b[j] * wgt; }
            u32x4 a, bq;
            a.x = pk2(v1a[0], v1a[1]); a.y = pk2(v1a[2], v1a[3]); a.z = pk2(v1a[4], v1a[5]); a.w = pk2(v1a[6], v1a[7]);
            bq.x = pk2(v1b[0], v1b[1]); bq.y = pk2(v1b[2], v1b[3]); bq.z = pk2(v1b[4], v1b[5]); bq.w = pk2(v1b[6], v1b[7]);
            *(LAS u32x4*)(L + L_VT + (2 * lane) * SV + 16 * w) = a; *(LAS u32x4*)(L + L_VT + (2 * lane + 1) * SV + 16 * w) = bq;
            a.x = pk2(v2a[0], v2a[1]); a.y = pk2(v2a[2], v2a[3]); a.z = pk2(v2a[4], v2a[5]); a.w = pk2(v2a[6], v2a[7]);
            bq.x = pk2(v2b[0], v2b[1]); bq.y = pk2(v2b[2], v2b[3]); bq.z = pk2(v2b[4], v2b[5]); bq.w = pk2(v2b[6], v2b[7]);
            *(LAS u32x4*)(L + L_VT2 + (2 * lane) * SV + 16 * w) = a; *(LAS u32x4*)(L + L_VT2 + (2 * lane + 1) * SV + 16 * w) = bq;
        }
        lds_barrier();
        if constexpr (PF) { if (ck + 1 < SEQ / 64) LOAD_CHUNK(((ck + 1) & (SEQ / 64 - 1)) * 64); }
        if (w >= 5) {
            const int sb = (w == 7) ? 1 : 0, tb = (w == 5) ? 0 : 1;
            f32x16 X; ZERO16(X);
#pragma unroll
            for (int k4 = 0; k4 < 8; k4 += 4) { bf16x8 fk[4], fq[4];
#pragma unroll
                for (int u = 0; u < 4; ++u) { fk[u] = ldfrag(L + L_KP + (32 * sb + r) * SQ + (16 * (k4 + u) + 8 * hh) * 2); fq[u] = ldfrag(L + L_QP + (32 * tb + r) * SQ + (16 * (k4 + u) + 8 * hh) * 2); }
#pragma unroll
                for (int u = 0; u < 4; ++u) X = mfma32(fk[u], fq[u], X); }
            const int t = 32 * tb + r;
#pragma unroll
            for (int hs = 0; hs < (TYPE == 2 ? 2 : 1); ++hs) {
                float ct = 0.f, ddt = 0.f;
                if constexpr (TYPE == 2) { ct = CUM[hs * 192 + t]; ddt = (hs == 0 ? Dh[0] : Dh[1]) / CUM[hs * 192 + 64 + t]; }
#pragma unroll
                for (int g = 0; g < 4; ++g) { const int s0 = 32 * sb + 8 * g + 4 * hh;
                    float x0 = X[4 * g], x1 = X[4 * g + 1], x2 = X[4 * g + 2], x3 = X[4 * g + 3];
                    if constexpr (TYPE == 2) { const f32x4 cs = *(const LAS f32x4*)(CUM + hs * 192 + s0);
                        x0 *= fexp(fminf(ct - cs.x, 0.f)); x1 *= fexp(fminf(ct - cs.y, 0.f)); x2 *= fexp(fminf(ct - cs.z, 0.f)); x3 *= fexp(fminf(ct - cs.w, 0.f));
                        x0 += (s0 == t) ? ddt : 0.f; x1 += (s0 + 1 == t) ? ddt : 0.f; x2 += (s0 + 2 == t) ? ddt : 0.f; x3 += (s0 + 3 == t) ? ddt : 0.f; }
                    x0 = (s0 <= t) ? x0 : 0.f; x1 = (s0 + 1 <= t) ? x1 : 0.f; x2 = (s0 + 2 <= t) ? x2 : 0.f; x3 = (s0 + 3 <= t) ? x3 : 0.f;
                    u32x2 p; p.x = pk2(x0, x1); p.y = pk2(x2, x3);
                    *(LAS u32x2*)(L + L_AM + hs * 9216 + t * SV + s0 * 2) = p; }
            }
        }
        f32x16 O[2]; bf16x8 Bv[4];
        const int hsw = w >> 1;
        if (w < NSW) {
            if constexpr (TYPE < 2) {
#pragma unroll
                for (int kt = 0; kt < 4; ++kt)
#pragma unroll
                    for (int g = 0; g < 4; ++g) { const f32x4 e = *(const LAS f32x4*)(E1 + 32 * kt + 8 * g + 4 * hh);
                        S[kt][4 * g] *= e.x; S[kt][4 * g + 1] *= e.y; S[kt][4 * g + 2] *= e.z; S[kt][4 * g + 3] *= e.w; }
            }
            ZERO16(O[0]); ZERO16(O[1]);
#pragma unroll
            for (int kt = 0; kt < 4; ++kt) {
                u32x2 ql[2][2], qh[2][2];
#pragma unroll
                for (int s = 0; s < 2; ++s)
#pragma unroll
                    for (int tt = 0; tt < 2; ++tt) { const LAS unsigned char* qp = L + L_QP + (32 * tt + r) * SQ + (32 * kt + 16 * s + 4 * hh) * 2;
                        ql[s][tt] = *(const LAS u32x2*)qp; qh[s][tt] = *(const LAS u32x2*)(qp + 16); }
#pragma unroll
                for (int s = 0; s < 2; ++s) {
                    u32x4 pa; pa.x = pk2(S[kt][8 * s], S[kt][8 * s + 1]); pa.y = pk2(S[kt][8 * s + 2], S[kt][8 * s + 3]); pa.z = pk2(S[kt][8 * s + 4], S[kt][8 * s + 5]); pa.w = pk2(S[kt][8 * s + 6], S[kt][8 * s + 7]);
                    const bf16x8 A = __builtin_bit_cast(bf16x8, pa);
#pragma unroll
                    for (int tt = 0; tt < 2; ++tt) O[tt] = mfma32(A, __builtin_bit_cast(bf16x8, (u32x4){ql[s][tt].x, ql[s][tt].y, qh[s][tt].x, qh[s][tt].y}), O[tt]);
                }
            }
            if constexpr (TYPE == 2) {
                const LAS float* cm = CUM + hsw * 192; const float e0 = cm[128 + r], e1 = cm[128 + 32 + r], sc = cm[128 + 63];
#pragma unroll
                for (int i = 0; i < 16; ++i) { O[0][i] *= e0; O[1][i] *= e1; }
#pragma unroll
                for (int kt = 0; kt < 4; ++kt)
#pragma unroll
                    for (int i = 0; i < 16; ++i) S[kt][i] *= sc;
            }
#pragma unroll
            for (int st = 0; st < 4; ++st) { bf16x8 kf[4];
                Bv[st] = ldfrag(L + (TYPE == 2 ? L_VT2 : L_VT) + (32 * w + r) * SV + (16 * st + 8 * hh) * 2);
#pragma unroll
                for (int kt = 0; kt < 4; ++kt) kf[kt] = ldfrag(L + L_KPT + (32 * kt + r) * SV + (16 * st + 8 * hh) * 2);
#pragma unroll
                for (int kt = 0; kt < 4; ++kt) S[kt] = mfma32(kf[kt], Bv[st], S[kt]); }
        }
        const int nt_ = tid >> 3, nseg = tid & 7;
        u32x4 gq[NC / 8];
        { const bf16_t* pg = c.proj + (size_t)(row0 + t0 + nt_) * LDP + colGate + nseg * NC;
#pragma unroll
          for (int q = 0; q < NC / 8; ++q) gq[q] = *(const u32x4*)(pg + 8 * q); }
        lds_barrier();
        if (w < NSW) {
#pragma unroll
            for (int st = 0; st < 4; ++st) { bf16x8 Av = Bv[st];
                if constexpr (TYPE == 2) Av = ldfrag(L + L_VT + (32 * w + r) * SV + (16 * st + 8 * hh) * 2);
#pragma unroll
                for (int tt = 0; tt < 2; ++tt) if (st < 2 || tt == 1)
                    O[tt] = mfma32(Av, ldfrag(L + L_AM + (TYPE == 2 ? hsw * 9216 : 0) + (32 * tt + r) * SV + (16 * st + 8 * hh) * 2), O[tt]); }
#pragma unroll
            for (int tt = 0; tt < 2; ++tt)
#pragma unroll
                for (int g = 0; g < 4; ++g) { u32x2 p; p.x = pk2(O[tt][4 * g], O[tt][4 * g + 1]); p.y = pk2(O[tt][4 * g + 2], O[tt][4 * g + 3]);
                    *(LAS u32x2*)(L + (32 * tt + r) * OS + (32 * w + 8 * g + 4 * hh) * 2) = p; }
        }
        lds_barrier();
        {
            float o[NC], gv[NC]; float ss = 0.f;
#pragma unroll
            for (int q = 0; q < NC / 8; ++q) { const u32x4 ov = *(const LAS u32x4*)(L + nt_ * OS + (nseg * NC + 8 * q) * 2);
                o[8 * q] = bflo(ov.x); o[8 * q + 1] = bfhi(ov.x); o[8 * q + 2] = bflo(ov.y); o[8 * q + 3] = bfhi(ov.y); o[8 * q + 4] = bflo(ov.z); o[8 * q + 5] = bfhi(ov.z); o[8 * q + 6] = bflo(ov.w); o[8 * q + 7] = bfhi(ov.w);
                gv[8 * q] = bflo(gq[q].x); gv[8 * q + 1] = bfhi(gq[q].x); gv[8 * q + 2] = bflo(gq[q].y); gv[8 * q + 3] = bfhi(gq[q].y); gv[8 * q + 4] = bflo(gq[q].z); gv[8 * q + 5] = bfhi(gq[q].z); gv[8 * q + 6] = bflo(gq[q].w); gv[8 * q + 7] = bfhi(gq[q].w); }
            if constexpr (TYPE == 2) {
#pragma unroll
                for (int e = 0; e < NC; ++e) o[e] *= gv[e];
            }
#pragma unroll
            for (int e = 0; e < NC; ++e) ss += o[e] * o[e];
            ss += shx(ss, 1, lane); ss += shx(ss, 2, lane); ss += shx(ss, 4, lane);
            float mul = 1.0f;
            if constexpr (TYPE == 0) mul = rsqrtf(ss * (1.0f / DV) + EPS);
            else { if (nseg == 0 && ck >= 0) atomicAdd((float*)(c.ctl + CW_STATS) + ((size_t)l * TP + row0 + t0 + nt_) * 6 + sidx, ss); }
            if constexpr (TYPE < 2) {
#pragma unroll
                for (int e = 0; e < NC; ++e) o[e] *= mul * gv[e];
            }
            bf16_t* pm = c.mix + (size_t)(row0 + t0 + nt_) * D_MIX + colOut + nseg * NC;
#pragma unroll
            for (int q = 0; q < NC / 8; ++q) { u32x4 ov; ov.x = pk2(o[8 * q], o[8 * q + 1]); ov.y = pk2(o[8 * q + 2], o[8 * q + 3]); ov.z = pk2(o[8 * q + 4], o[8 * q + 5]); ov.w = pk2(o[8 * q + 6], o[8 * q + 7]);
                *(u32x4*)(pm + 8 * q) = ov; }
        }
    }
#undef LOAD_CHUNK
    if (w < NSW) {
        const int lane2 = get_tid(c.wave) & 63, r = lane2 & 31, hh = lane2 >> 5;
        if constexpr (TYPE < 2) {
#pragma unroll
            for (int kt = 0; kt < 4; ++kt)
#pragma unroll
                for (int g = 0; g < 4; ++g) { const f32x4 e = *(const LAS f32x4*)(E2 + 32 * kt + 8 * g + 4 * hh);
                    S[kt][4 * g] *= e.x; S[kt][4 * g + 1] *= e.y; S[kt][4 * g + 2] *= e.z; S[kt][4 * g + 3] *= e.w; }
        }
        float* sout; int sk, sv, vb;
        if constexpr (TYPE == 0) { sout = c.out + O_HG_P + (((size_t)l * NB + b) * 8 + hu) * 16384; sk = 128; sv = 1; vb = 32 * w; }
        else if constexpr (TYPE == 1) { sout = c.out + O_GLA_P + (((size_t)l * NB + b) * 4 + (hu >> 1)) * 32768; sk = 256; sv = 1; vb = 128 * (hu & 1) + 32 * w; }
        else { sout = c.out + O_SSD_P + (((size_t)l * NB + b) * 16 + 2 * hu + (w >> 1)) * 8192; sk = 1; sv = 128; vb = 32 * (w & 1); }
#pragma unroll
        for (int kt = 0; kt < 4; ++kt)
#pragma unroll
            for (int i = 0; i < 16; ++i) sout[(32 * kt + crow(i, hh)) * sk + (vb + r) * sv] = S[kt][i];
    }
}

constexpr int R_WT = 74752;
DI void rg_load_gates(const Ctx& c, int l, int n, int tid, int j, int hh, bf16x8 (&Br)[8], bf16x8 (&Bi)[8]) {
    LAS unsigned char* L = c.lds;
    const float* wr = c.in[I_WR] + (size_t)(l * 8 + n) * 128 * 128; const float* wi = c.in[I_WI] + (size_t)(l * 8 + n) * 128 * 128;
    __syncthreads();
    f32x4 v[16];
#pragma unroll
    for (int q = 0; q < 16; ++q) { const int e = tid + 512 * q, mat = e >> 12, rem = e & 4095; v[q] = *(const f32x4*)((mat ? wi : wr) + rem * 4); }
#pragma unroll
    for (int q = 0; q < 16; ++q) { const int e = tid + 512 * q, mat = e >> 12, rem = e & 4095, i = rem >> 5, j4 = (rem & 31) * 4;
        LAS unsigned char* p = L + R_WT + mat * 34816 + j4 * SQ + i * 2;
        *(LAS bf16_t*)(p) = (bf16_t)f2bf(v[q].x); *(LAS bf16_t*)(p + SQ) = (bf16_t)f2bf(v[q].y); *(LAS bf16_t*)(p + 2 * SQ) = (bf16_t)f2bf(v[q].z); *(LAS bf16_t*)(p + 3 * SQ) = (bf16_t)f2bf(v[q].w); }
    __syncthreads();
#pragma unroll
    for (int ks = 0; ks < 8; ++ks) { Br[ks] = ldfrag(L + R_WT + j * SQ + (16 * ks + 8 * hh) * 2); Bi[ks] = ldfrag(L + R_WT + 34816 + j * SQ + (16 * ks + 8 * hh) * 2); }
}
constexpr int R_XCB = 0, R_XCF = 17408, R_SUMA = 50176, R_SUMU = 58368, R_HIN = 66560;
DI void rg_chunk_unit(const Ctx& c, int l, int b, int n) {
    LAS unsigned char* L = c.lds;
    const int tid = get_tid(c.wave), lane = tid & 63, w = c.wave, r = lane & 31, hh = lane >> 5;
    const int tb = w >> 2, jb = w & 3;
    const int j = 32 * jb + r, ch = n * 128 + j;
    const int row0 = b * SEQ;
    const bf16_t* P = c.proj;
    LAS float* XCF = (LAS float*)(L + R_XCF); LAS float* SUMA = (LAS float*)(L + R_SUMA); LAS float* SUMU = (LAS float*)(L + R_SUMU); LAS float* HIN = (LAS float*)(L + R_HIN);
    bf16x8 Br[8], Bi[8];
    rg_load_gates(c, l, n, tid, j, hh, Br, Bi);
    const float sp = softplus(-c.in[I_LAM][l * 1024 + ch]), brv = c.in[I_BR][(l * 8 + n) * 128 + j], biv = c.in[I_BI][(l * 8 + n) * 128 + j];
    float cw[4][2], cb[2];
#pragma unroll
    for (int e = 0; e < 2; ++e) {
#pragma unroll
        for (int m = 0; m < 4; ++m) cw[m][e] = c.in[I_RCW][l * 4 * 1024 + m * 1024 + n * 128 + 2 * lane + e];
        cb[e] = c.in[I_RCB][l * 1024 + n * 128 + 2 * lane + e]; }
    float hcarry = 0.f;
    unsigned ux[11]; bf16_t gtr[16];
#define RG_LOAD(tn) do { const bf16_t* pq_ = P + (size_t)(row0 + (tn) + 8 * w) * LDP + C_RGX + n * 128 + 2 * lane; const bool first_ = ((tn) == 0 && w == 0); \
        _Pragma("unroll") for (int jx = 0; jx < 11; ++jx) ux[jx] = (first_ && jx < 3) ? 0u : *(const unsigned*)(pq_ + (ptrdiff_t)(jx - 3) * LDP); \
        const bf16_t* pg_ = P + (size_t)(row0 + (tn) + 32 * tb) * LDP; const int goff_ = 4 * hh * LDP + C_RGG + ch; \
        _Pragma("unroll") for (int i = 0; i < 16; ++i) gtr[i] = (pg_ + (size_t)((i & 3) + 8 * (i >> 2)) * LDP)[goff_]; } while (0)
    RG_LOAD(0);
    for (int ck = -(SEQ / 64) * (PROBE_RG_REP - 1); ck < SEQ / 64; ++ck) {
        if (PROBE_RG_REP > 1 && ck == 0) hcarry = 0.f;
        const int t0 = (ck & (SEQ / 64 - 1)) * 64;
#pragma unroll
        for (int i = 0; i < 8; ++i) { const int t = 8 * w + i;
            const float x0 = cb[0] + cw[0][0] * bflo(ux[i]) + cw[1][0] * bflo(ux[i + 1]) + cw[2][0] * bflo(ux[i + 2]) + cw[3][0] * bflo(ux[i + 3]);
            const float x1 = cb[1] + cw[0][1] * bfhi(ux[i]) + cw[1][1] * bfhi(ux[i + 1]) + cw[2][1] * bfhi(ux[i + 2]) + cw[3][1] * bfhi(ux[i + 3]);
            *(LAS f32x2*)(XCF + t * 128 + 2 * lane) = (f32x2){x0, x1}; *(LAS unsigned*)(L + R_XCB + t * SQ + 4 * lane) = pk2(x0, x1); }
        float gt[16];
#pragma unroll
        for (int i = 0; i < 16; ++i) gt[i] = bf1(gtr[i]);
        lds_barrier();
        if (ck + 1 < SEQ / 64) RG_LOAD(((ck + 1) & (SEQ / 64 - 1)) * 64);
        f32x16 R, I; ZERO16(R); ZERO16(I);
#pragma unroll
        for (int ks = 0; ks < 8; ++ks) { const bf16x8 a = ldfrag(L + R_XCB + (32 * tb + r) * SQ + (16 * ks + 8 * hh) * 2); R = mfma32(a, Br[ks], R); I = mfma32(a, Bi[ks], I); }
        float av[16], uv[16];
#pragma unroll
        for (int i = 0; i < 16; ++i) { const int t = 32 * tb + crow(i, hh); const float xc = XCF[t * 128 + j];
            const float e1 = fexp(fminf(-(R[i] + brv), 40.f)), e2 = fexp(fminf(-(I[i] + biv), 40.f)), p1 = 1.0f + e1, p2 = 1.0f + e2, inv = rcp(p1 * p2);
            const float rr = p2 * inv, ii = p1 * inv;
            const float la = -8.0f * rr * sp, a = fexp(la), x2 = 2.0f * la;
            const float ser = -x2 * (1.0f + 0.5f * x2 * (1.0f + 0.33333334f * x2 * (1.0f + 0.25f * x2 * (1.0f + 0.2f * x2))));
            const float om = fabsf(x2) < 0.25f ? ser : 1.0f - a * a;
            av[i] = a; uv[i] = __builtin_amdgcn_sqrtf(fmaxf(om, 0.f)) * (ii * xc); }
#pragma unroll
        for (int g = 0; g < 4; ++g) { float A = 1.f, U = 0.f;
#pragma unroll
            for (int m = 0; m < 4; ++m) { U = av[4 * g + m] * U + uv[4 * g + m]; A *= av[4 * g + m]; }
            const int gi = 8 * tb + 2 * g + hh; SUMA[gi * 128 + j] = A; SUMU[gi * 128 + j] = U; }
        lds_barrier();
        if (tid < 128) { float hc = hcarry;
#pragma unroll
            for (int gi = 0; gi < 16; ++gi) { HIN[gi * 128 + tid] = hc; hc = SUMA[gi * 128 + tid] * hc + SUMU[gi * 128 + tid]; }
            hcarry = hc; }
        lds_barrier();
        { bf16_t* pm = c.mix + (size_t)(row0 + t0 + 32 * tb) * D_MIX; const int moff = 4 * hh * D_MIX + 1024 + ch;
#pragma unroll
          for (int g = 0; g < 4; ++g) { float hc = HIN[(8 * tb + 2 * g + hh) * 128 + j];
#pragma unroll
            for (int m = 0; m < 4; ++m) { const int i = 4 * g + m; hc = av[i] * hc + uv[i];
                (pm + (size_t)((i & 3) + 8 * (i >> 2)) * D_MIX)[moff] = (bf16_t)f2bf(hc * gt[i]); } } }
    }
#undef RG_LOAD
    if (tid < 128) c.out[O_RG_P + ((size_t)l * NB + b) * 1024 + n * 128 + tid] = hcarry;
}

DI void rg_sample_unit(const Ctx& c, int l, int n) {
    LAS unsigned char* L = c.lds;
    const int tid = get_tid(c.wave), lane = tid & 63, w = c.wave, r = lane & 31, hh = lane >> 5;
    const int tb = w >> 2, jb = w & 3;
    const int j = 32 * jb + r, ch = n * 128 + j;
    LAS float* XCF = (LAS float*)(L + R_XCF);
    bf16x8 Br[8], Bi[8];
    rg_load_gates(c, l, n, tid, j, hh, Br, Bi);
    const float sp = softplus(-c.in[I_LAM][l * 1024 + ch]), brv = c.in[I_BR][(l * 8 + n) * 128 + j], biv = c.in[I_BI][(l * 8 + n) * 128 + j];
    float cw[4][2], cb[2];
#pragma unroll
    for (int e = 0; e < 2; ++e) {
#pragma unroll
        for (int m = 0; m < 4; ++m) cw[m][e] = c.in[I_RCW][l * 4 * 1024 + m * 1024 + n * 128 + 2 * lane + e];
        cb[e] = c.in[I_RCB][l * 1024 + n * 128 + 2 * lane + e]; }
    for (int chunk = 0; chunk < 2; ++chunk) {
        __syncthreads();
#pragma unroll
        for (int i = 0; i < 8; ++i) { const int t = 8 * w + i, s = 64 * chunk + t;
            const float* buf = c.in[I_SRGC] + ((size_t)l * DEC + s) * 3 * 1024 + n * 128 + 2 * lane;
            const f32x2 b0 = *(const f32x2*)buf, b1 = *(const f32x2*)(buf + 1024), b2 = *(const f32x2*)(buf + 2048), xn = (f32x2){ps4(c.projs + (size_t)s * LDP + C_RGX + n * 128 + 2 * lane), ps4(c.projs + (size_t)s * LDP + C_RGX + n * 128 + 2 * lane + 1)} * row_rstd(c.rowsq + (size_t)l * M_PAD, TP + s);
            const float x0 = cb[0] + cw[0][0] * b0.x + cw[1][0] * b1.x + cw[2][0] * b2.x + cw[3][0] * xn.x;
            const float x1 = cb[1] + cw[0][1] * b0.y + cw[1][1] * b1.y + cw[2][1] * b2.y + cw[3][1] * xn.y;
            *(LAS f32x2*)(XCF + t * 128 + 2 * lane) = (f32x2){x0, x1}; *(LAS unsigned*)(L + R_XCB + t * SQ + 4 * lane) = pk2(x0, x1); }
        __syncthreads();
        f32x16 R, I; ZERO16(R); ZERO16(I);
#pragma unroll
        for (int ks = 0; ks < 8; ++ks) { const bf16x8 a = ldfrag(L + R_XCB + (32 * tb + r) * SQ + (16 * ks + 8 * hh) * 2); R = mfma32(a, Br[ks], R); I = mfma32(a, Bi[ks], I); }
#pragma unroll
        for (int i = 0; i < 16; ++i) { const int t = 32 * tb + crow(i, hh), s = 64 * chunk + t;
            const float rr = sigm(R[i] + brv), ii = sigm(I[i] + biv), xc = XCF[t * 128 + j];
            const float la = -8.0f * rr * sp, a = fexp(la);
            const float hn = a * c.in[I_SRG][((size_t)l * DEC + s) * 1024 + ch] + sqrtf(fmaxf(neg_expm1(2.0f * la), 0.f)) * (ii * xc);
            c.mix[(size_t)(TP + s) * D_MIX + 1024 + ch] = (bf16_t)f2bf(hn * silu(ps4(c.projs + (size_t)s * LDP + C_RGG + ch) * row_rstd(c.rowsq + (size_t)l * M_PAD, TP + s)));
            c.out[O_RG_S + ((size_t)l * DEC + s) * 1024 + ch] = hn; }
    }
}

#ifndef PROBE_REP_LONG
#define PROBE_REP_LONG 1
#endif
#ifndef PROBE_G1_REP
#define PROBE_G1_REP 1
#endif
#ifndef PROBE_REP_SHORT
#define PROBE_REP_SHORT 1
#endif
DI void xbc_prepass_item(const Ctx& c, int l, int it) {
    const int tid = get_tid(c.wave);
    const float* scw = c.in[I_SCW] + (size_t)l * 4 * 1536; const float* scb = c.in[I_SCB] + (size_t)l * 1536;
    const int r0 = it * 32; const bool head = (r0 & (SEQ - 1)) == 0;
    for (int p = tid; p < 768; p += 512) {
        float cw[4][2], cb[2];
#pragma unroll
        for (int e = 0; e < 2; ++e) { cb[e] = scb[2 * p + e];
#pragma unroll
            for (int m = 0; m < 4; ++m) cw[m][e] = scw[m * 1536 + 2 * p + e]; }
        const bf16_t* src = c.proj + (size_t)r0 * LDP + C_XBC + 2 * p; bf16_t* dst = c.xbcs + (size_t)r0 * 1536 + 2 * p;
        unsigned u[35];
#pragma unroll
        for (int i = 0; i < 35; ++i) u[i] = (head && i < 3) ? 0u : *(const unsigned*)(src + (ptrdiff_t)(i - 3) * LDP);
#pragma unroll
        for (int i = 0; i < 32; ++i) {
            const float a = silu(cb[0] + cw[0][0] * bflo(u[i]) + cw[1][0] * bflo(u[i + 1]) + cw[2][0] * bflo(u[i + 2]) + cw[3][0] * bflo(u[i + 3]));
            const float b = silu(cb[1] + cw[0][1] * bfhi(u[i]) + cw[1][1] * bfhi(u[i + 1]) + cw[2][1] * bfhi(u[i + 2]) + cw[3][1] * bfhi(u[i + 3]));
            *(unsigned*)(dst + (size_t)i * 1536) = pk2(a, b); }
    }
}
DI void phase_mixer(int l, int wv) {
    const Ctx c = make_ctx(wv);
    constexpr int PER_B = 8 + 8 + 8 + 8;
    constexpr int N_LONG = NB * PER_B, N_SHORT = 8 + DEC * 3;
    constexpr int NREP = 1;
    volatile LAS int* slot = (volatile LAS int*)(c.lds + MISC_OFF + 64);
    unsigned* xpre = c.ctl + CW_XPRE + 64 * l;
    if (c.wg >= N_LONG || c.G <= N_LONG) {
        const int nfree = c.G > N_LONG ? c.G - N_LONG : c.G, first = c.G > N_LONG ? c.wg - N_LONG : c.wg; int done = 0;
        for (int it = first; it < TP / 32; it += nfree) { xbc_prepass_item(c, l, it); ++done; }
        asm volatile("s_waitcnt vmcnt(0)" ::: "memory"); __syncthreads();
        if (c.tid == 0) { __builtin_amdgcn_fence(__ATOMIC_RELEASE, "agent"); asm volatile("s_waitcnt vmcnt(0)" ::: "memory"); __hip_atomic_fetch_add(xpre, (unsigned)done, __ATOMIC_RELAXED, __HIP_MEMORY_SCOPE_AGENT); }
    }
    for (int rep = 0; rep < NREP; ++rep) {
    unsigned* ctr = c.ctl + CW_QCTR + 64 * (l * 4 + rep);
    int cur = c.wg; bool dyn = false;
    for (;;) {
        int item;
        if (!dyn) { if (cur < N_LONG) { item = cur; cur += c.G; } else { dyn = true; continue; } }
        else {
            __syncthreads();
            if (c.tid == 0) *slot = (int)atomicAdd(ctr, 1u);
            __syncthreads();
            item = N_LONG + *slot;
            if (item >= N_LONG + N_SHORT) break;
        }
        if (item < N_LONG) {
            const int b = item & 3, u = item >> 2;
            if (u < 8) la_head_unit<1>(c, l, b, u); else if (u < 16) la_head_unit<0>(c, l, b, u - 8); else if (u < 24) {
                if (c.tid == 0) { unsigned sp = 0; while (__hip_atomic_load(xpre, __ATOMIC_RELAXED, __HIP_MEMORY_SCOPE_AGENT) < (unsigned)(TP / 32)) { __builtin_amdgcn_s_sleep(8); if (++sp > (1u << 22)) break; }
                    __builtin_amdgcn_fence(__ATOMIC_ACQUIRE, "agent"); asm volatile("s_waitcnt vmcnt(0)" ::: "memory"); }
                __syncthreads();
                la_head_unit<2>(c, l, b, u - 16); } else rg_chunk_unit(c, l, b, u - 24);
            __syncthreads();
        } else { const int it = item - N_LONG;
            for (int rp = 0; rp < PROBE_REP_SHORT; ++rp) { if (it < 8) rg_sample_unit(c, l, it); else sample_item(c, l, (it - 8) / 3, (it - 8) % 3); } }
    }
    __syncthreads();
    }
}

DI void phase_finalize(int l, int wv) {
    const Ctx c = make_ctx(wv);
    const int gw = c.wg * 8 + c.wave, NGW = c.G * 8, lane = c.lane;
    const float* ssn = c.in[I_SSN] + (size_t)l * 1024;
    const float* stats = (const float*)(c.ctl + CW_STATS) + (size_t)l * TP * 6;
    const f32x4 w00 = *(const f32x4*)(ssn + lane * 16), w01 = *(const f32x4*)(ssn + lane * 16 + 4), w10 = *(const f32x4*)(ssn + lane * 16 + 8), w11 = *(const f32x4*)(ssn + lane * 16 + 12);
    for (int r0 = gw; r0 < TP; r0 += 4 * NGW) {
        u32x4 sv[4][2], gv[4][2]; float rs[4], rg[4];
#pragma unroll
        for (int i = 0; i < 4; ++i) { const int r = r0 + i * NGW;
            if (r < TP) { const bf16_t* mrow = c.mix + (size_t)r * D_MIX;
                rs[i] = stats[(size_t)r * 6 + (lane >> 5)]; rg[i] = stats[(size_t)r * 6 + 2 + (lane >> 4)];
                sv[i][0] = *(const u32x4*)(mrow + 3072 + lane * 16); sv[i][1] = *(const u32x4*)(mrow + 3072 + lane * 16 + 8);
                gv[i][0] = *(const u32x4*)(mrow + 2048 + lane * 16); gv[i][1] = *(const u32x4*)(mrow + 2048 + lane * 16 + 8); } }
#pragma unroll
        for (int i = 0; i < 4; ++i) { const int r = r0 + i * NGW;
            if (r < TP) { bf16_t* mrow = c.mix + (size_t)r * D_MIX;
                const float s = rsqrtf(rs[i] * (1.0f / 512.0f) + EPS), g = rsqrtf(rg[i] * (1.0f / 256.0f) + EPS);
#pragma unroll
                for (int q = 0; q < 2; ++q) { const u32x4 ov = sv[i][q]; const f32x4 w0 = q ? w10 : w00, w1 = q ? w11 : w01; u32x4 nv;
                    nv.x = pk2(bflo(ov.x) * s * w0.x, bfhi(ov.x) * s * w0.y); nv.y = pk2(bflo(ov.y) * s * w0.z, bfhi(ov.y) * s * w0.w);
                    nv.z = pk2(bflo(ov.z) * s * w1.x, bfhi(ov.z) * s * w1.y); nv.w = pk2(bflo(ov.w) * s * w1.z, bfhi(ov.w) * s * w1.w); *(u32x4*)(mrow + 3072 + lane * 16 + 8 * q) = nv;
                    const u32x4 gg = gv[i][q]; u32x4 ng;
                    ng.x = pk2(bflo(gg.x) * g, bfhi(gg.x) * g); ng.y = pk2(bflo(gg.y) * g, bfhi(gg.y) * g); ng.z = pk2(bflo(gg.z) * g, bfhi(gg.z) * g); ng.w = pk2(bflo(gg.w) * g, bfhi(gg.w) * g); *(u32x4*)(mrow + 2048 + lane * 16 + 8 * q) = ng; } } }
    }
    const int gt = c.wg * 512 + c.tid, NGT = c.G * 512;
    for (int i = gt; i < NB * 3 * 2560; i += NGT) {
        const int q = i / 7680, e = i % 7680, j = e / 2560, ch = e % 2560; const bool isrg = ch < 1024; const int chh = isrg ? ch : ch - 1024;
        const float v = bf1(c.proj[(size_t)(q * SEQ + SEQ - 3 + j) * LDP + (isrg ? C_RGX : C_XBC) + chh]);
        c.out[isrg ? O_RGC_P + ((size_t)l * NB + q) * 3072 + j * 1024 + chh : O_SSDC_P + ((size_t)l * NB + q) * 4608 + j * 1536 + chh] = v;
    }
    for (int i = gt; i < DEC * 1280; i += NGT) {
        const int s = i / 1280, e = i % 1280;
        if (e < 512) ((f32x4*)(c.out + O_RGC_S + ((size_t)l * DEC + s) * 3072))[e] = ((const f32x4*)(c.in[I_SRGC] + ((size_t)l * DEC + s) * 3072 + 1024))[e];
        else ((f32x4*)(c.out + O_SSDC_S + ((size_t)l * DEC + s) * 4608))[e - 512] = ((const f32x4*)(c.in[I_SSSDC] + ((size_t)l * DEC + s) * 4608 + 1536))[e - 512];
    }
    for (int i = gt; i < DEC * 2560; i += NGT) {
        const int s = i / 2560, ch = i % 2560; const bool isrg = ch < 1024; const int chh = isrg ? ch : ch - 1024;
        const float v = ps4(c.projs + (size_t)s * LDP + (isrg ? C_RGX : C_XBC) + chh) * row_rstd(c.rowsq + (size_t)l * M_PAD, TP + s);
        c.out[isrg ? O_RGC_S + ((size_t)l * DEC + s) * 3072 + 2048 + chh : O_SSDC_S + ((size_t)l * DEC + s) * 4608 + 3072 + chh] = v;
    }
}

DI void phase_dt(const Ctx& c, int l) {
    LAS float* PT = (LAS float*)c.lds;
    const int tid = get_tid(c.wave), lane = tid & 63, w = c.wave, r = lane & 31, hh = lane >> 5;
    for (int rt = c.wg; rt < TP / 32; rt += c.G) {
        const bf16_t* pa = c.xb + (size_t)(rt * 32 + r) * D_MODEL + w * 256 + 8 * hh;
        const bf16_t* pb = c.win + ((size_t)l * LDP + C_DT + r) * D_MODEL + w * 256 + 8 * hh;
        f32x16 acc; ZERO16(acc);
#pragma unroll
        for (int k4 = 0; k4 < 16; k4 += 8) { bf16x8 fa[8], fb[8];
#pragma unroll
            for (int u = 0; u < 8; ++u) { fa[u] = *(const bf16x8*)(pa + 16 * (k4 + u)); fb[u] = *(const bf16x8*)(pb + 16 * (k4 + u)); }
#pragma unroll
            for (int u = 0; u < 8; ++u) acc = mfma32(fa[u], fb[u], acc); }
        __syncthreads();
#pragma unroll
        for (int i = 0; i < 16; ++i) PT[w * 1024 + crow(i, hh) * 32 + r] = acc[i];
        __syncthreads();
        { const int row = tid >> 4, col = tid & 15; float s = 0.f;
#pragma unroll
          for (int q = 0; q < 8; ++q) s += PT[q * 1024 + row * 32 + col];
          c.dtb[(size_t)(rt * 32 + row) * 16 + col] = softplus(s * row_rstd(c.rowsq + (size_t)l * M_PAD, rt * 32 + row) + c.in[I_DTB][l * 16 + col]); }
    }
}

DI void g2_sample(const Ctx& c, int l) {
    LAS float* PT = (LAS float*)c.lds;
    const int tid = get_tid(c.wave), lane = tid & 63, w = c.wave, rr = lane & 15, quad = lane >> 4;
    float* rsq_next = c.rowsq + (size_t)(l + 1) * M_PAD;
    for (int ct = c.wg; ct < D_MODEL / 8; ct += c.G) {
        const bf16_t* pa = c.mix + (size_t)(TP + rr) * D_MIX + 512 * w + 8 * quad;
        const bf16_t* pb = c.wout + (size_t)l * D_MODEL * D_MIX + (size_t)(8 * ct + (rr & 7)) * D_MIX + 512 * w + 8 * quad;
        f32x4 acc[8];
#pragma unroll
        for (int rt = 0; rt < 8; ++rt) acc[rt] = (f32x4){0.f, 0.f, 0.f, 0.f};
#pragma unroll 1
        for (int k2 = 0; k2 < 16; k2 += 2) { bf16x8 fa[2][8], fb[2];
#pragma unroll
            for (int u = 0; u < 2; ++u) { fb[u] = *(const bf16x8*)(pb + 32 * (k2 + u));
#pragma unroll
                for (int rt = 0; rt < 8; ++rt) fa[u][rt] = *(const bf16x8*)(pa + (size_t)16 * rt * D_MIX + 32 * (k2 + u)); }
#pragma unroll
            for (int u = 0; u < 2; ++u) { const bf16x8 z = {0, 0, 0, 0, 0, 0, 0, 0}; const bf16x8 bb = rr < 8 ? fb[u] : z;
#pragma unroll
                for (int rt = 0; rt < 8; ++rt) acc[rt] = __builtin_amdgcn_mfma_f32_16x16x32_bf16(fa[u][rt], bb, acc[rt], 0, 0, 0); } }
        __syncthreads();
#pragma unroll
        for (int rt = 0; rt < 8; ++rt)
#pragma unroll
            for (int j = 0; j < 4; ++j) PT[(w * 128 + 16 * rt + 4 * quad + j) * 16 + rr] = acc[rt][j];
        __syncthreads();
        { const int row = tid >> 2, c2 = 2 * (tid & 3); float x0 = 0.f, x1 = 0.f;
#pragma unroll
          for (int q = 0; q < 8; ++q) { const f32x2 t = *(const LAS f32x2*)(PT + (q * 128 + row) * 16 + c2); x0 += t.x; x1 += t.y; }
          unsigned* xp = (unsigned*)(c.xb + (size_t)(TP + row) * D_MODEL + 8 * ct + c2); const unsigned o = *xp;
          x0 += bflo(o); x1 += bfhi(o); *xp = pk2(x0, x1);
          float ss = x0 * x0 + x1 * x1; ss += shx(ss, 1, lane); ss += shx(ss, 2, lane);
          if ((tid & 3) == 0) atomicAdd(rsq_next + TP + row, ss); }
    }
}

__global__ void __launch_bounds__(512, 2) mk_fwd(Params p) {
    extern __shared__ __attribute__((aligned(16))) unsigned char lds_raw[];
    LAS unsigned char* lds = (LAS unsigned char*)lds_raw;
    volatile LAS unsigned* misc = (volatile LAS unsigned*)(lds + MISC_OFF);
    const int wv = __builtin_amdgcn_readfirstlane(threadIdx.x >> 6);
    if (threadIdx.x < 32) misc[threadIdx.x] = 0u;
    __syncthreads();
    const int lo = p.ph_lo, hi = p.ph_hi;
    unsigned* barw = (unsigned*)(p.ws + WS_CTL) + CW_BAR;
    XcdBarrier bar; bar.bar = barw; bar.x = 0; bar.st = misc;
    if (hi - lo > 1) bar = xcd_barrier_post(barw, misc, get_tid(wv));
#define PH_IN(k) (lo <= (k) && (k) < hi)
#define SEAM(k) do { if (PH_IN(k) && PH_IN((k) + 1)) xcd_barrier(bar, wv); } while (0)
    if (PH_IN(0)) { phase_prologue(wv); }
    SEAM(0);
    for (int l = 0; l < DEPTH; ++l) {
        const int pb = 1 + 4 * l;
        if (PH_IN(pb)) {
            __syncthreads();
            const Ctx c = make_ctx(wv);
            {
                pg8::Gemm g{c.xb, c.win + (size_t)l * LDP * D_MODEL, TP, N_MAIN, D_MODEL, D_MODEL, D_MODEL}; pg8::StaticOrder S; S.init(TP, N_MAIN, c.G, c.wg); S.rep = PROBE_G1;
                pg8::EpiProj E{c.proj, c.lb + (size_t)l * 1024, c.in[I_HGN] + (size_t)l * 1024, c.in[I_GLN] + (size_t)l * 1024, c.in[I_GBU] + (size_t)l * 512, c.rowsq + (size_t)l * M_PAD};
                pg8::gemm_phase<pg8::EpiProj, pg8::StaticOrder>(c.lds, g, S, E, wv); }
            __syncthreads();
            {
                const int pn = c.wg % 49, ks = c.wg / 49;
                pg8::Gemm g{c.xb + (size_t)TP * D_MODEL + ks * 512, c.win + (size_t)l * LDP * D_MODEL + ks * 512, 256, LDP, 512, D_MODEL, D_MODEL};
                pg8::OneUnit S{0, pn, c.wg < 196 ? 1 : 0};
                pg8::EpiSample E{c.projs + (size_t)ks * PST};
                pg8::gemm_phase<pg8::EpiSample, pg8::OneUnit>(c.lds, g, S, E, wv); }
            __syncthreads();
            phase_dt(c, l);
            __syncthreads();
        }
        SEAM(pb);
        if (PH_IN(pb + 1)) phase_mixer(l, wv);
        SEAM(pb + 1);
        if (PH_IN(pb + 2)) phase_finalize(l, wv);
        SEAM(pb + 2);
        if (PH_IN(pb + 3)) {
            __syncthreads();
            const Ctx c = make_ctx(wv);
            {
                pg8::Gemm g{c.mix, c.wout + (size_t)l * D_MODEL * D_MIX, TP, D_MODEL, D_MIX, D_MIX, D_MIX}; pg8::StaticOrder S; S.init(TP, D_MODEL, c.G, c.wg);
                pg8::EpiResid E{c.xb, c.rowsq + (size_t)(l + 1) * M_PAD};
                pg8::gemm_phase<pg8::EpiResid, pg8::StaticOrder>(c.lds, g, S, E, wv); }
            __syncthreads();
            g2_sample(c, l);
            __syncthreads();
        }
        SEAM(pb + 3);
    }
    if (PH_IN(NPHASE - 1)) phase_final_norm(wv);
#undef PH_IN
#undef SEAM
}

extern "C" void kernel_launch(void* const* d_in, const int* in_sizes, int n_in, void* d_out, int out_size, void* d_ws, size_t ws_size, hipStream_t stream) {
    static int grid = 0;
    if (grid == 0) {
        if (n_in != N_INPUTS || (size_t)out_size != O_END || ws_size < WS_END) { fprintf(stderr, "kernel_launch: unexpected shapes (n_in %d out %d ws %zu)\n", n_in, out_size, ws_size); grid = -1; return; }
        int dev = 0, cus = 0;
        if (hipGetDevice(&dev) != hipSuccess || hipDeviceGetAttribute(&cus, hipDeviceAttributeMultiprocessorCount, dev) != hipSuccess) { grid = -1; return; }
        if (hipFuncSetAttribute((const void*)mk_fwd, hipFuncAttributeMaxDynamicSharedMemorySize, LDS_BYTES) != hipSuccess) { fprintf(stderr, "kernel_launch: hipFuncSetAttribute failed\n"); grid = -1; return; }
        int per_cu = 0;
        if (hipOccupancyMaxActiveBlocksPerMultiprocessor(&per_cu, (const void*)mk_fwd, 512, LDS_BYTES) != hipSuccess || per_cu < 1) fprintf(stderr, "kernel_launch: occupancy query says %d\n", per_cu);
        (void)hipGetLastError();
        grid = cus;
    }
    if (grid < 0) return;
    (void)hipMemsetAsync((char*)d_ws + WS_CTL, 0, CTL_ZERO_BYTES, stream);
    Params p{};
    for (int i = 0; i < N_INPUTS; ++i) p.in[i] = (const float*)d_in[i];
    p.out = (float*)d_out; p.ws = (unsigned char*)d_ws;
#if MK_ONE_LAUNCH
    p.ph_lo = 0; p.ph_hi = NPHASE;
    hipLaunchKernelGGL(mk_fwd, dim3(grid), dim3(512), LDS_BYTES, stream, p);
#else
    for (int ph = 0; ph < NPHASE; ++ph) { p.ph_lo = ph; p.ph_hi = ph + 1; hipLaunchKernelGGL(mk_fwd, dim3(grid), dim3(512), LDS_BYTES, stream, p); }
#endif
}
```

Baseline: 3.230 ms.

## Fold finalize norm phase into output GEMM via K-segment rescaling, plus scheduling tweaks

Removes the separate finalize phase, which renormalized the GLA and SSD mixer outputs in memory, and its grid barrier. The output-projection GEMM instead applies per-row group-norm scale factors to the accumulators at K-segment boundaries, using a per-tile table built in LDS; the SSD norm weight is folded into the transposed w_out in the prologue. It also rebalances the input GEMM column order with a lookup table, software-pipelines the sample state-update loads with a three-deep register buffer, and splits the xBC prepass counter so the last SSD chunk waits separately. In exchange the output GEMM loses its persistent tile scheduling and takes extra syncs per tile, and the running rescale of partial sums can change rounding.

```diff
diff --git a/kernel.hip b/kernel.hip
--- a/kernel.hip
+++ b/kernel.hip
@@ -53,7 +53,7 @@
 constexpr int CW_BAR = 4096, CW_QCTR = 16384, CW_XPRE = 24576  , CW_STATS = 32768, CW_ROWSQ = 262144;
 static_assert(CW_STATS + DEPTH * TP * 6 <= CW_ROWSQ && (size_t)(CW_ROWSQ + (DEPTH + 1) * M_PAD) * 4 <= CTL_ZERO_BYTES, "ctl map");
 constexpr int LDS_BYTES = 147456, MISC_OFF = LDS_BYTES - 256;
-constexpr int NPHASE = 2 + 4 * DEPTH;
+constexpr int NPHASE = 2 + 3 * DEPTH;
 
 typedef unsigned short bf16_t;
 typedef short bf16x8 __attribute__((ext_vector_type(8)));
@@ -167,19 +167,25 @@
 struct Unit { int pm, pn; };
 struct Gemm { const bf16_t* A; const bf16_t* Bt; int M, N, K, lda, ldb; };
 struct StaticOrder {
-    int nM, nN, nwg, G, c, rep = 1;
+    int nM, nN, nwg, G, c, rep = 1, balance = 0;
     DI void init(int M, int N, int G_, int c_) { nM = M / BM; nN = N / BM; nwg = nM * nN; G = G_; c = c_; }
     DI bool next(int i, Unit& u) const {
         const long L = (long)(i / rep) * G + c; if (L >= nwg) return false;
         int wgid = (int)L; { const int q = nwg / NXCD, r = nwg % NXCD, xcd = wgid % NXCD, off = wgid / NXCD; wgid = (xcd < r ? xcd * (q + 1) : r * (q + 1) + (xcd - r) * q) + off; }
         const int nig = WGM * nN, gid = wgid / nig, fm = gid * WGM, gsz = (nM - fm) < WGM ? (nM - fm) : WGM;
-        u.pm = fm + ((wgid % nig) % gsz); u.pn = (wgid % nig) / gsz; return true;
+        u.pm = fm + ((wgid % nig) % gsz); u.pn = (wgid % nig) / gsz;
+        if (balance) {
+            const int p = u.pn / 24, r = u.pn % 24, i = r >> 2, j = r & 3;
+            const unsigned long long T0 = 0x1810080c0004ull  , T1 = 0x2a1e1c161424ull  , T2 = 0x2e2c28262220ull  ;
+            u.pn = p == 0 ? (int)((T0 >> (8 * i)) & 0xff) + j : j < 2 ? (int)((T1 >> (8 * i)) & 0xff) + j : (int)((T2 >> (8 * i)) & 0xff) + (j - 2);
+        }
+        return true;
     }
     DI void a_ready(const Unit&) const {}
     DI void done(const Unit&) const {}
 };
 struct EpiProj {
-    static constexpr bool PERM = true, TWICE = PROBE_G1_NOEPI != 0;
+    static constexpr bool PERM = true, TWICE = PROBE_G1_NOEPI != 0, KSCALE = false;
     bf16_t* P; const float* lb; const float* hgn; const float* gln; const float* bup; const float* rsq;
     template <int MODE>
     DI void body(const f32x4 (&acc)[2][2][4][2], bf16_t* prow, const float* vec, float scale, const float (&rs)[2][4]) const {
@@ -240,7 +246,7 @@
     }
 };
 struct EpiSample {
-    static constexpr bool PERM = false, TWICE = false;
+    static constexpr bool PERM = false, TWICE = false, KSCALE = false;
     float* PS;
     DI void operator()(const f32x4 (&acc)[2][2][4][2], const Unit& u, int wr, int wc, int fr, int fq) const {
         const int row0 = wr * 64 + fr, col0 = u.pn * BM + wc * 32 + 4 * fq;
@@ -253,9 +259,18 @@
     }
 };
 struct EpiResid {
-    static constexpr bool PERM = true, TWICE = false;
-    bf16_t* xb; float* rsq_next;
-    DI void operator()(const f32x4 (&acc)[2][2][4][2], const Unit& u, int wr, int wc, int fr, int fq) const {
+    static constexpr bool PERM = true, TWICE = false, KSCALE = true;
+    bf16_t* xb; float* rsq_next; const LAS float* tab;
+    DI void rescale(f32x4 (&acc)[2][2][4][2], int seg, int wr, int fr) const {
+#pragma unroll
+        for (int ai = 0; ai < 2; ++ai)
+#pragma unroll
+            for (int m = 0; m < 4; ++m) { const float r = tab[seg * 256 + ai * HALF + wr * 64 + m * 16 + fr];
+#pragma unroll
+                for (int bj = 0; bj < 2; ++bj) { acc[ai][bj][m][0] = acc[ai][bj][m][0] * r; acc[ai][bj][m][1] = acc[ai][bj][m][1] * r; } }
+    }
+    DI void operator()(f32x4 (&acc)[2][2][4][2], const Unit& u, int wr, int wc, int fr, int fq) const {
+        rescale(acc, 6, wr, fr);
         const int row0 = u.pm * BM + wr * 64 + fr, col0 = u.pn * BM + wc * 32 + 8 * fq;
 #pragma unroll
         for (int ai = 0; ai < 2; ++ai) {
@@ -335,6 +350,7 @@
             const char* a2 = last ? nA : cA + (size_t)(t + 2) * kstep; const char* b2 = last ? nB : cB + (size_t)(t + 2) * kstep;
             const char* a3 = a2 + kstep; const char* b3 = b2 + kstep;
             if (last && has_next) S.a_ready(nxt);
+            if constexpr (Epi::KSCALE) { if (t >= 32 && (t & 3) == 0 && (t < 48 || (t & 7) == 0)) E.rescale(acc, t < 48 ? (t - 32) >> 2 : 4 + ((t - 48) >> 3), wr, fr); }
             PG8_LDB(B0, 0, 0); PG8_SCHED; PG8_LDA(At, 0, 0); PG8_STAGE(PG8_SA(1, 1), a1 + hstepA, voffA);
             PG8_WAIT_L(8); PG8_BAR; PG8_WAIT_L(0); PG8_MMA(0, 0, At, B0); PG8_BAR; PG8_SCHED;
             PG8_LDB(B1, 0, 1); PG8_STAGE(PG8_SB(0, 0), b2, voffB);
@@ -434,7 +450,7 @@
         if (r < I_A) { const int kb = r / NB1, nb = r % NB1; p0_transpose_item(win, N_IN, 64 * kb, 32 * nb, wt, D_MODEL, 32 * nb, scr, c.lane, rmsw); }
         else if (r < I_A + I_B) { r -= I_A; const int kb = r / NB2, nb = r % NB2; p0_transpose_item(win, N_IN, 64 * kb, SRC_SSZ + 32 * nb, wt, D_MODEL, C_SSZ + 32 * nb, scr, c.lane, rmsw); }
         else { r -= I_A + I_B; const int kb = r / (D_MODEL / 32), nb = r % (D_MODEL / 32);
-            p0_transpose_item(c.in[I_WOUT] + (size_t)l * D_MIX * D_MODEL, D_MODEL, 64 * kb, 32 * nb, c.wout + (size_t)l * D_MODEL * D_MIX, D_MIX, 32 * nb, scr, c.lane, nullptr); }
+            p0_transpose_item(c.in[I_WOUT] + (size_t)l * D_MIX * D_MODEL, D_MODEL, 64 * kb, 32 * nb, c.wout + (size_t)l * D_MODEL * D_MIX, D_MIX, 32 * nb, scr, c.lane, kb >= 48 ? c.in[I_SSN] + (size_t)l * 1024 - 3072 : nullptr); }
     }
     const int gt = c.wg * 512 + c.tid, NGT = c.G * 512;
     for (int it = gw; it < DEPTH * 32 * 8; it += NGW) {
@@ -526,45 +542,46 @@
         const int vq = lane & 31, kh = lane >> 5, vb = (type == 0 ? h * 128 : h * 256 + voff) + 4 * vq, qb = h * 128;
         const f32x4 vv = *(const LAS f32x4*)(VS + vb); f32x4 o4 = (f32x4){0.f, 0.f, 0.f, 0.f};
         const int eo = kh * RS + voff + 4 * vq;
-#pragma unroll 2
-        for (int k8 = 0; k8 < 64; k8 += 8) {
-            f32x4 st[8];
-#pragma unroll
-            for (int u = 0; u < 8; ++u) st[u] = *(const f32x4*)(s0 + (size_t)(2 * (k8 + u)) * RS + eo);
-#pragma unroll
-            for (int u = 0; u < 8; ++u) { const int k = 2 * (k8 + u) + kh; const float fk = FS[qb + k], kk = KS[qb + k], qk = QS[qb + k];
-                st[u] = st[u] * fk + vv * kk; o4 += st[u] * qk; *(f32x4*)(so + (size_t)(2 * (k8 + u)) * RS + eo) = st[u]; }
-        }
+        f32x4 st[3][8];
+#define SI_LOAD(bf, kb) do { _Pragma("unroll") for (int u = 0; u < 8; ++u) st[bf][u] = *(const f32x4*)(s0 + (size_t)(2 * (8 * (kb) + u)) * RS + eo); } while (0)
+        SI_LOAD(0, 0); SI_LOAD(1, 1);
+#pragma unroll
+        for (int kb = 0; kb < 8; ++kb) {
+            if (kb + 2 < 8) SI_LOAD((kb + 2) % 3, kb + 2);
+#pragma unroll
+            for (int u = 0; u < 8; ++u) { const int k = 2 * (8 * kb + u) + kh; const float fk = FS[qb + k], kk = KS[qb + k], qk = QS[qb + k];
+                f32x4 t = st[kb % 3][u] * fk + vv * kk; o4 += t * qk; *(f32x4*)(so + (size_t)(2 * (8 * kb + u)) * RS + eo) = t; }
+        }
+#undef SI_LOAD
         o4.x += shx(o4.x, 32, lane); o4.y += shx(o4.y, 32, lane); o4.z += shx(o4.z, 32, lane); o4.w += shx(o4.w, 32, lane);
         if (kh == 0) *(LAS f32x4*)(OS_ + vb) = o4;
     } else {
         LAS float* PART = sm + SM_PART + w * 2304;
         const int nq = lane & 31, ph = lane >> 5, g = w >> 2;
         const f32x4 B4 = *(const LAS f32x4*)(KS + g * 128 + 4 * nq), C4 = *(const LAS f32x4*)(QS + g * 128 + 4 * nq);
-#pragma unroll 1
-        for (int hx = 0; hx < 2; ++hx) { const int h = 2 * w + hx;
-            const size_t sb = (((size_t)l * DEC + s) * 16 + h) * 8192;
-            const float* s0 = c.in[I_SSSD] + sb; float* so = c.out + O_SSD_S + sb;
+        const float* s0 = c.in[I_SSSD] + (((size_t)l * DEC + s) * 16 + 2 * w) * 8192; float* so = c.out + O_SSD_S + (((size_t)l * DEC + s) * 16 + 2 * w) * 8192;
+        const int eo = ph * 128 + 4 * nq;
+        f32x4 st[3][8];
+#define SI_LOAD(bf, kb) do { _Pragma("unroll") for (int u = 0; u < 8; ++u) st[bf][u] = *(const f32x4*)(s0 + (size_t)((kb) >> 2) * 8192 + (size_t)(2 * (8 * ((kb) & 3) + u)) * 128 + eo); } while (0)
+        SI_LOAD(0, 0); SI_LOAD(1, 1);
+#pragma unroll
+        for (int kb = 0; kb < 8; ++kb) { const int h = 2 * w + (kb >> 2);
+            if (kb + 2 < 8) SI_LOAD((kb + 2) % 3, kb + 2);
             const float dt = FS[h], dA = FS[16 + h];
-            const int eo = ph * 128 + 4 * nq;
-#pragma unroll 2
-            for (int p8 = 0; p8 < 32; p8 += 8) {
-                f32x4 st[8];
-#pragma unroll
-                for (int u = 0; u < 8; ++u) st[u] = *(const f32x4*)(s0 + (size_t)(2 * (p8 + u)) * 128 + eo);
-#pragma unroll
-                for (int u = 0; u < 8; ++u) { const int p = 2 * (p8 + u) + ph; const float xv = VS[h * 64 + p] * dt;
-                    st[u] = st[u] * dA + B4 * xv; *(f32x4*)(so + (size_t)(2 * (p8 + u)) * 128 + eo) = st[u];
-                    PART[p * 36 + nq] = (st[u].x * C4.x + st[u].y * C4.y) + (st[u].z * C4.z + st[u].w * C4.w); }
-            }
-            asm volatile("s_waitcnt lgkmcnt(0)" ::: "memory");
-            { float o = 0.f;
-#pragma unroll
-              for (int q = 0; q < 8; ++q) { const f32x4 t = *(const LAS f32x4*)(PART + lane * 36 + 4 * q); o += (t.x + t.y) + (t.z + t.w); }
-              const float x = VS[h * 64 + lane], z = (ps4(pr + C_SSZ + h * 64 + lane) * rs);
-              OS_[h * 64 + lane] = (o + c.in[I_SD][l * 16 + h] * x) * silu(z); }
-            asm volatile("s_waitcnt lgkmcnt(0)" ::: "memory");
-        }
+#pragma unroll
+            for (int u = 0; u < 8; ++u) { const int p = 2 * (8 * (kb & 3) + u) + ph; const float xv = VS[h * 64 + p] * dt;
+                const f32x4 t = st[kb % 3][u] * dA + B4 * xv; *(f32x4*)(so + (size_t)(kb >> 2) * 8192 + (size_t)(2 * (8 * (kb & 3) + u)) * 128 + eo) = t;
+                PART[p * 36 + nq] = (t.x * C4.x + t.y * C4.y) + (t.z * C4.z + t.w * C4.w); }
+            if ((kb & 3) == 3) {
+                asm volatile("s_waitcnt lgkmcnt(0)" ::: "memory");
+                float o = 0.f;
+#pragma unroll
+                for (int q = 0; q < 8; ++q) { const f32x4 tt = *(const LAS f32x4*)(PART + lane * 36 + 4 * q); o += (tt.x + tt.y) + (tt.z + tt.w); }
+                const float x = VS[h * 64 + lane], z = (ps4(pr + C_SSZ + h * 64 + lane) * rs);
+                OS_[h * 64 + lane] = (o + c.in[I_SD][l * 16 + h] * x) * silu(z);
+                asm volatile("s_waitcnt lgkmcnt(0)" ::: "memory"); }
+        }
+#undef SI_LOAD
     }
     __syncthreads();
     { const f32x2 o2 = *(const LAS f32x2*)(OS_ + 2 * tid);
@@ -576,7 +593,8 @@
       else if (type == 1) { ss = WSUM[w & ~1] + WSUM[w | 1]; gsz = 256.f; nw = c.in[I_GLN] + (size_t)l * 1024; mcol = 2048; gcol = C_GLG; }
       else { const int b4 = w & ~3; ss = (WSUM[b4] + WSUM[b4 + 1]) + (WSUM[b4 + 2] + WSUM[b4 + 3]); gsz = 512.f; nw = c.in[I_SSN] + (size_t)l * 1024; mcol = 3072; }
       const float rstd = rsqrtf(ss / gsz + EPS);
-      float y0 = o2.x * rstd * nw[2 * tid], y1 = o2.y * rstd * nw[2 * tid + 1];
+      float y0 = o2.x * rstd, y1 = o2.y * rstd;
+      if (type < 2) { y0 *= nw[2 * tid]; y1 *= nw[2 * tid + 1]; }
       if (type < 2) { y0 *= silu((ps4(pr + gcol + 2 * tid) * rs)); y1 *= silu((ps4(pr + gcol + 2 * tid + 1) * rs)); }
       *(unsigned*)(c.mix + (size_t)(TP + s) * D_MIX + mcol + 2 * tid) = pk2(y0, y1); }
 }
@@ -626,6 +644,11 @@
 #pragma unroll
             for (int kt = 0; kt < 4; ++kt) ZERO16(S[kt]); }
         const int t0 = (ck & (SEQ / 64 - 1)) * 64;
+        if constexpr (TYPE == 2) { if ((ck & (SEQ / 64 - 1)) == 15) {
+            if (tid == 0) { unsigned* xp1 = c.ctl + CW_XPRE + 128 * l + 64; unsigned sp = 0;
+                while (__hip_atomic_load(xp1, __ATOMIC_RELAXED, __HIP_MEMORY_SCOPE_AGENT) < 128u) { __builtin_amdgcn_s_sleep(8); if (++sp > (1u << 22)) break; }
+                __builtin_amdgcn_fence(__ATOMIC_ACQUIRE, "agent"); asm volatile("s_waitcnt vmcnt(0)" ::: "memory"); }
+            __syncthreads(); } }
         LAS float* CUM = (LAS float*)(L + L_CUM + (ck & 1) * 1536);
         if constexpr (!PF) LOAD_CHUNK(t0);
         float qa[8], qb[8], ka[8], kb[8], ga[8], gb[8], xa[8], xb[8]; unsigned uv[8];
@@ -900,9 +923,11 @@
             for (int m = 0; m < 4; ++m) { U = av[4 * g + m] * U + uv[4 * g + m]; A *= av[4 * g + m]; }
             const int gi = 8 * tb + 2 * g + hh; SUMA[gi * 128 + j] = A; SUMU[gi * 128 + j] = U; }
         lds_barrier();
-        if (tid < 128) { float hc = hcarry;
-#pragma unroll
-            for (int gi = 0; gi < 16; ++gi) { HIN[gi * 128 + tid] = hc; hc = SUMA[gi * 128 + tid] * hc + SUMU[gi * 128 + tid]; }
+        if (tid < 128) { float hc = hcarry, sa[16], su[16];
+#pragma unroll
+            for (int gi = 0; gi < 16; ++gi) { sa[gi] = SUMA[gi * 128 + tid]; su[gi] = SUMU[gi * 128 + tid]; }
+#pragma unroll
+            for (int gi = 0; gi < 16; ++gi) { HIN[gi * 128 + tid] = hc; hc = sa[gi] * hc + su[gi]; }
             hcarry = hc; }
         lds_barrier();
         { bf16_t* pm = c.mix + (size_t)(row0 + t0 + 32 * tb) * D_MIX; const int moff = 4 * hh * D_MIX + 1024 + ch;
@@ -966,7 +991,8 @@
 DI void xbc_prepass_item(const Ctx& c, int l, int it) {
     const int tid = get_tid(c.wave);
     const float* scw = c.in[I_SCW] + (size_t)l * 4 * 1536; const float* scb = c.in[I_SCB] + (size_t)l * 1536;
-    const int r0 = it * 32; const bool head = (r0 & (SEQ - 1)) == 0;
+    const int r0 = ((it & 7) >> 1) * SEQ + (it >> 3) * 64 + (it & 1) * 32;
+    const bool head = (r0 & (SEQ - 1)) == 0;
     for (int p = tid; p < 768; p += 512) {
         float cw[4][2], cb[2];
 #pragma unroll
@@ -990,12 +1016,15 @@
     constexpr int N_LONG = NB * PER_B, N_SHORT = 8 + DEC * 3;
     constexpr int NREP = 1;
     volatile LAS int* slot = (volatile LAS int*)(c.lds + MISC_OFF + 64);
-    unsigned* xpre = c.ctl + CW_XPRE + 64 * l;
+    unsigned* xpre = c.ctl + CW_XPRE + 128 * l;
     if (c.wg >= N_LONG || c.G <= N_LONG) {
-        const int nfree = c.G > N_LONG ? c.G - N_LONG : c.G, first = c.G > N_LONG ? c.wg - N_LONG : c.wg; int done = 0;
-        for (int it = first; it < TP / 32; it += nfree) { xbc_prepass_item(c, l, it); ++done; }
-        asm volatile("s_waitcnt vmcnt(0)" ::: "memory"); __syncthreads();
-        if (c.tid == 0) { __builtin_amdgcn_fence(__ATOMIC_RELEASE, "agent"); asm volatile("s_waitcnt vmcnt(0)" ::: "memory"); __hip_atomic_fetch_add(xpre, (unsigned)done, __ATOMIC_RELAXED, __HIP_MEMORY_SCOPE_AGENT); }
+        const int nfree = c.G > N_LONG ? c.G - N_LONG : c.G, first = c.G > N_LONG ? c.wg - N_LONG : c.wg;
+        for (int it = first; it < TP / 32; it += nfree) {
+            xbc_prepass_item(c, l, it);
+            asm volatile("s_waitcnt vmcnt(0)" ::: "memory"); __syncthreads();
+            if (c.tid == 0) { __builtin_amdgcn_fence(__ATOMIC_RELEASE, "agent"); asm volatile("s_waitcnt vmcnt(0)" ::: "memory");
+                __hip_atomic_fetch_add(xpre + (it < 128 ? 0 : 64), 1u, __ATOMIC_RELAXED, __HIP_MEMORY_SCOPE_AGENT); }
+        }
     }
     for (int rep = 0; rep < NREP; ++rep) {
     unsigned* ctr = c.ctl + CW_QCTR + 64 * (l * 4 + rep);
@@ -1013,7 +1042,7 @@
         if (item < N_LONG) {
             const int b = item & 3, u = item >> 2;
             if (u < 8) la_head_unit<1>(c, l, b, u); else if (u < 16) la_head_unit<0>(c, l, b, u - 8); else if (u < 24) {
-                if (c.tid == 0) { unsigned sp = 0; while (__hip_atomic_load(xpre, __ATOMIC_RELAXED, __HIP_MEMORY_SCOPE_AGENT) < (unsigned)(TP / 32)) { __builtin_amdgcn_s_sleep(8); if (++sp > (1u << 22)) break; }
+                if (c.tid == 0) { unsigned sp = 0; while (__hip_atomic_load(xpre, __ATOMIC_RELAXED, __HIP_MEMORY_SCOPE_AGENT) < 128u) { __builtin_amdgcn_s_sleep(8); if (++sp > (1u << 22)) break; }
                     __builtin_amdgcn_fence(__ATOMIC_ACQUIRE, "agent"); asm volatile("s_waitcnt vmcnt(0)" ::: "memory"); }
                 __syncthreads();
                 la_head_unit<2>(c, l, b, u - 16); } else rg_chunk_unit(c, l, b, u - 24);
@@ -1025,32 +1054,8 @@
     }
 }
 
-DI void phase_finalize(int l, int wv) {
-    const Ctx c = make_ctx(wv);
-    const int gw = c.wg * 8 + c.wave, NGW = c.G * 8, lane = c.lane;
-    const float* ssn = c.in[I_SSN] + (size_t)l * 1024;
-    const float* stats = (const float*)(c.ctl + CW_STATS) + (size_t)l * TP * 6;
-    const f32x4 w00 = *(const f32x4*)(ssn + lane * 16), w01 = *(const f32x4*)(ssn + lane * 16 + 4), w10 = *(const f32x4*)(ssn + lane * 16 + 8), w11 = *(const f32x4*)(ssn + lane * 16 + 12);
-    for (int r0 = gw; r0 < TP; r0 += 4 * NGW) {
-        u32x4 sv[4][2], gv[4][2]; float rs[4], rg[4];
-#pragma unroll
-        for (int i = 0; i < 4; ++i) { const int r = r0 + i * NGW;
-            if (r < TP) { const bf16_t* mrow = c.mix + (size_t)r * D_MIX;
-                rs[i] = stats[(size_t)r * 6 + (lane >> 5)]; rg[i] = stats[(size_t)r * 6 + 2 + (lane >> 4)];
-                sv[i][0] = *(const u32x4*)(mrow + 3072 + lane * 16); sv[i][1] = *(const u32x4*)(mrow + 3072 + lane * 16 + 8);
-                gv[i][0] = *(const u32x4*)(mrow + 2048 + lane * 16); gv[i][1] = *(const u32x4*)(mrow + 2048 + lane * 16 + 8); } }
-#pragma unroll
-        for (int i = 0; i < 4; ++i) { const int r = r0 + i * NGW;
-            if (r < TP) { bf16_t* mrow = c.mix + (size_t)r * D_MIX;
-                const float s = rsqrtf(rs[i] * (1.0f / 512.0f) + EPS), g = rsqrtf(rg[i] * (1.0f / 256.0f) + EPS);
-#pragma unroll
-                for (int q = 0; q < 2; ++q) { const u32x4 ov = sv[i][q]; const f32x4 w0 = q ? w10 : w00, w1 = q ? w11 : w01; u32x4 nv;
-                    nv.x = pk2(bflo(ov.x) * s * w0.x, bfhi(ov.x) * s * w0.y); nv.y = pk2(bflo(ov.y) * s * w0.z, bfhi(ov.y) * s * w0.w);
-                    nv.z = pk2(bflo(ov.z) * s * w1.x, bfhi(ov.z) * s * w1.y); nv.w = pk2(bflo(ov.w) * s * w1.z, bfhi(ov.w) * s * w1.w); *(u32x4*)(mrow + 3072 + lane * 16 + 8 * q) = nv;
-                    const u32x4 gg = gv[i][q]; u32x4 ng;
-                    ng.x = pk2(bflo(gg.x) * g, bfhi(gg.x) * g); ng.y = pk2(bflo(gg.y) * g, bfhi(gg.y) * g); ng.z = pk2(bflo(gg.z) * g, bfhi(gg.z) * g); ng.w = pk2(bflo(gg.w) * g, bfhi(gg.w) * g); *(u32x4*)(mrow + 2048 + lane * 16 + 8 * q) = ng; } } }
-    }
-    const int gt = c.wg * 512 + c.tid, NGT = c.G * 512;
+DI void conv_states(const Ctx& c, int l) {
+    const int gt = c.wg * 512 + get_tid(c.wave), NGT = c.G * 512;
     for (int i = gt; i < NB * 3 * 2560; i += NGT) {
         const int q = i / 7680, e = i % 7680, j = e / 2560, ch = e % 2560; const bool isrg = ch < 1024; const int chh = isrg ? ch : ch - 1024;
         const float v = bf1(c.proj[(size_t)(q * SEQ + SEQ - 3 + j) * LDP + (isrg ? C_RGX : C_XBC) + chh]);
@@ -1144,12 +1149,12 @@
     if (PH_IN(0)) { phase_prologue(wv); }
     SEAM(0);
     for (int l = 0; l < DEPTH; ++l) {
-        const int pb = 1 + 4 * l;
+        const int pb = 1 + 3 * l;
         if (PH_IN(pb)) {
             __syncthreads();
             const Ctx c = make_ctx(wv);
             {
-                pg8::Gemm g{c.xb, c.win + (size_t)l * LDP * D_MODEL, TP, N_MAIN, D_MODEL, D_MODEL, D_MODEL}; pg8::StaticOrder S; S.init(TP, N_MAIN, c.G, c.wg); S.rep = PROBE_G1;
+                pg8::Gemm g{c.xb, c.win + (size_t)l * LDP * D_MODEL, TP, N_MAIN, D_MODEL, D_MODEL, D_MODEL}; pg8::StaticOrder S; S.init(TP, N_MAIN, c.G, c.wg); S.rep = PROBE_G1; S.balance = 1;
                 pg8::EpiProj E{c.proj, c.lb + (size_t)l * 1024, c.in[I_HGN] + (size_t)l * 1024, c.in[I_GLN] + (size_t)l * 1024, c.in[I_GBU] + (size_t)l * 512, c.rowsq + (size_t)l * M_PAD};
                 pg8::gemm_phase<pg8::EpiProj, pg8::StaticOrder>(c.lds, g, S, E, wv); }
             __syncthreads();
@@ -1166,20 +1171,32 @@
         SEAM(pb);
         if (PH_IN(pb + 1)) phase_mixer(l, wv);
         SEAM(pb + 1);
-        if (PH_IN(pb + 2)) phase_finalize(l, wv);
-        SEAM(pb + 2);
-        if (PH_IN(pb + 3)) {
+        if (PH_IN(pb + 2)) {
             __syncthreads();
             const Ctx c = make_ctx(wv);
             {
                 pg8::Gemm g{c.mix, c.wout + (size_t)l * D_MODEL * D_MIX, TP, D_MODEL, D_MIX, D_MIX, D_MIX}; pg8::StaticOrder S; S.init(TP, D_MODEL, c.G, c.wg);
-                pg8::EpiResid E{c.xb, c.rowsq + (size_t)(l + 1) * M_PAD};
-                pg8::gemm_phase<pg8::EpiResid, pg8::StaticOrder>(c.lds, g, S, E, wv); }
+                LAS float* tab = (LAS float*)(c.lds + pg8::STAGE_BYTES);
+                pg8::EpiResid E{c.xb, c.rowsq + (size_t)(l + 1) * M_PAD, tab};
+                const float* stats = (const float*)(c.ctl + CW_STATS) + (size_t)l * TP * 6;
+                for (int i = 0; ; ++i) { pg8::Unit u; if (!S.next(i, u)) break;
+                    __syncthreads();
+                    { const int tid = get_tid(wv);
+                      if (tid < 256) { const float* st = stats + (size_t)(u.pm * 256 + tid) * 6;
+                        const f32x2 sa = *(const f32x2*)st, sb = *(const f32x2*)(st + 2), sc = *(const f32x2*)(st + 4);
+                        const float d0 = __builtin_amdgcn_rsqf(sa.x * (1.0f / 512.0f) + EPS), d1 = __builtin_amdgcn_rsqf(sa.y * (1.0f / 512.0f) + EPS);
+                        const float g0 = __builtin_amdgcn_rsqf(sb.x * (1.0f / 256.0f) + EPS), g1 = __builtin_amdgcn_rsqf(sb.y * (1.0f / 256.0f) + EPS), g2 = __builtin_amdgcn_rsqf(sc.x * (1.0f / 256.0f) + EPS), g3 = __builtin_amdgcn_rsqf(sc.y * (1.0f / 256.0f) + EPS);
+                        tab[tid] = rcp(g0); tab[256 + tid] = g0 * rcp(g1); tab[512 + tid] = g1 * rcp(g2); tab[768 + tid] = g2 * rcp(g3); tab[1024 + tid] = g3 * rcp(d0); tab[1280 + tid] = d0 * rcp(d1); tab[1536 + tid] = d1; } }
+                    __syncthreads();
+                    pg8::OneUnit O{u.pm, u.pn, 1};
+                    pg8::gemm_phase<pg8::EpiResid, pg8::OneUnit>(c.lds, g, O, E, wv); }
+            }
             __syncthreads();
             g2_sample(c, l);
             __syncthreads();
-        }
-        SEAM(pb + 3);
+            conv_states(c, l);
+        }
+        SEAM(pb + 2);
     }
     if (PH_IN(NPHASE - 1)) phase_final_norm(wv);
 #undef PH_IN
```

After: 3.196 ms. Within noise of the previous version (-1.1%).
